# Kernel optimization log

Measured on AMD Instinct MI355X. Metric: run time of the kernel, lower is better.

Reference implementation:

```python
"""One layer of a bidirectional hybrid encoder trunk with parallel head groups (Hymba-style).

Per layer:
  h   = RMSNorm(x)
  p   = h @ W_in, with columns partitioned among the two head groups of the mixing width
  A   = HGRN2 head group: bidirectional gated linear recurrence with state expansion,
        forget gate f = lb + (1 - lb) * sigmoid(W_f h) (separate forward / backward gates),
        S_t = diag(f_t) S_{t-1} + (1 - f_t) i_t^T, o_t = S_t^T q_t, evaluated chunkwise;
        fwd + bwd summed, per-head RMSNorm, SiLU output gate
  B   = multi-head latent attention: low-rank compressed q and kv, decoupled shared rotary key,
        per-head QK RMSNorm, dense bidirectional softmax attention over 128-query blocks
  x   = x + W_out [A ; B]
  x   = x + W_down relu(W_up RMSNorm(x))^2

Inputs:  x (BATCH, SEQ, D_MODEL) float32, positions (BATCH, SEQ) int32, weights (leading DEPTH axis).
Output:  (BATCH, SEQ, D_MODEL).
"""
import jax, jax.numpy as jnp
from jax import lax

D_MODEL = 1024
BATCH = 32
SEQ = 2048
DEPTH = 1

NORM_EPS = 1e-6
HG_HEADS = 4
HG_DK = 128
HG_DV = 128
HG_F = HG_HEADS * HG_DK
HG_WIDTH = HG_HEADS * HG_DV
HG_CHUNK = 64
MLA_HEADS = 4
MLA_NOPE = 128
MLA_ROPE = 64
MLA_V = 128
MLA_QK = MLA_NOPE + MLA_ROPE
Q_LORA = 384
KV_LORA = 256
MLA_WIDTH = MLA_HEADS * MLA_V
ROPE_THETA = 10000.0
Q_BLOCK = 128
D_MIX = HG_WIDTH + MLA_WIDTH
D_FF = 4 * D_MODEL
IN_SIZES = (HG_F, HG_F, HG_F, HG_WIDTH, HG_WIDTH, Q_LORA, KV_LORA, MLA_ROPE)
D_IN = HG_F * 3 + HG_WIDTH * 2 + Q_LORA + KV_LORA + MLA_ROPE


def rms_norm(t, gain):
    tf = t.astype(jnp.float32)
    y = tf * lax.rsqrt(jnp.mean(tf * tf, axis=-1, keepdims=True) + NORM_EPS)
    return (y * gain.astype(jnp.float32)).astype(t.dtype)


def apply_rope(t, cos, sin):
    half = t.shape[-1] // 2
    t1, t2 = t[..., :half], t[..., half:]
    cos = cos.astype(t.dtype)
    sin = sin.astype(t.dtype)
    return jnp.concatenate([t1 * cos - t2 * sin, t2 * cos + t1 * sin], axis=-1)


def rope_tables(positions):
    inv_freq = ROPE_THETA ** (-jnp.arange(0, MLA_ROPE, 2, dtype=jnp.float32) / MLA_ROPE)
    ang = positions.astype(jnp.float32)[..., None] * inv_freq
    return jnp.cos(ang), jnp.sin(ang)


def hgrn2_direction(q, k, v, log_f):
    """Chunkwise gated linear recurrence along axis 1 (in order of increasing index).
    q, k, log_f: (B, S, H, Dk); v: (B, S, H, Dv); all float32. Returns (B, S, H, Dv)."""
    b_, s_, h_, dk = q.shape
    dv = v.shape[-1]
    nc = s_ // HG_CHUNK

    def to_chunks(t):
        return t.reshape(b_, nc, HG_CHUNK, h_, t.shape[-1]).transpose(1, 0, 3, 2, 4)

    order_mask = jnp.tril(jnp.ones((HG_CHUNK, HG_CHUNK), dtype=bool))

    def step(state, inp):
        q_c, k_c, v_c, g_c = inp
        b = jnp.cumsum(g_c, axis=2)
        o_inter = jnp.einsum('bhtd,bhde->bhte', q_c * jnp.exp(b), state)
        diff = b[:, :, :, None, :] - b[:, :, None, :, :]
        decay = jnp.exp(jnp.where(order_mask[:, :, None], diff, -jnp.inf))
        scores = jnp.einsum('bhtsd,bhsd->bhts', q_c[:, :, :, None, :] * decay, k_c)
        o_intra = jnp.einsum('bhts,bhse->bhte', scores, v_c)
        b_last = b[:, :, -1:, :]
        new_state = (jnp.exp(b_last[:, :, 0, :, None]) * state
                     + jnp.einsum('bhsd,bhse->bhde', k_c * jnp.exp(b_last - b), v_c))
        return new_state, o_inter + o_intra

    state0 = jnp.zeros((b_, h_, dk, dv), jnp.float32)
    _, o = lax.scan(step, state0, (to_chunks(q), to_chunks(k), to_chunks(v), to_chunks(log_f)))
    return o.transpose(1, 0, 3, 2, 4).reshape(b_, s_, h_, dv)


def hgrn2_group(q_lin, ff_lin, fb_lin, i_lin, g_lin, lb, out_gain):
    """Bidirectional HGRN2 head group. lb: (2, HG_F) lower bounds for fwd / bwd gates."""
    b_, s_, _ = q_lin.shape
    dtype = q_lin.dtype
    heads_k = lambda t: t.astype(jnp.float32).reshape(b_, s_, HG_HEADS, HG_DK)
    q = heads_k(q_lin)
    v = i_lin.astype(jnp.float32).reshape(b_, s_, HG_HEADS, HG_DV)

    def gate(logit, lb_dir):
        f = lb_dir + (1.0 - lb_dir) * jax.nn.sigmoid(logit.astype(jnp.float32))
        return heads_k(jnp.log(f)), heads_k(1.0 - f)

    logf_f, k_f = gate(ff_lin, lb[0])
    logf_b, k_b = gate(fb_lin, lb[1])
    flip = lambda t: jnp.flip(t, axis=1)
    o_fwd = hgrn2_direction(q, k_f, v, logf_f)
    o_bwd = flip(hgrn2_direction(flip(q), flip(k_b), flip(v), flip(logf_b)))
    o = rms_norm(o_fwd + o_bwd, out_gain)
    o = o.reshape(b_, s_, HG_WIDTH) * jax.nn.silu(g_lin.astype(jnp.float32))
    return o.astype(dtype)


def blocked_attention(q, k, v):
    """Dense bidirectional softmax attention swept over 128-query blocks.
    q, k: (B, S, H, Dqk); v: (B, S, H, Dv). Returns (B, S, H, Dv)."""
    b_, s_, h_, d_ = q.shape
    nb = s_ // Q_BLOCK
    qb = (q * (MLA_QK ** -0.5)).reshape(b_, nb, Q_BLOCK, h_, d_).transpose(1, 0, 2, 3, 4)

    def one_block(qi):
        s = jnp.einsum('bqhd,bkhd->bhqk', qi, k).astype(jnp.float32)
        p = jax.nn.softmax(s, axis=-1).astype(v.dtype)
        return jnp.einsum('bhqk,bkhe->bqhe', p, v)

    o = lax.map(one_block, qb)
    return o.transpose(1, 0, 2, 3, 4).reshape(b_, s_, h_, v.shape[-1])


def mla_group(c_q, c_kv, k_rope, cos, sin, g_cq, w_q_up, g_ckv, w_kv_up, g_q_norm, g_k_norm, g_out):
    b_, s_, _ = c_q.shape
    q = (rms_norm(c_q, g_cq) @ w_q_up).reshape(b_, s_, MLA_HEADS, MLA_QK)
    kv = (rms_norm(c_kv, g_ckv) @ w_kv_up).reshape(b_, s_, MLA_HEADS, MLA_NOPE + MLA_V)
    k_nope, v = kv[..., :MLA_NOPE], kv[..., MLA_NOPE:]
    k_pe = jnp.broadcast_to(k_rope[:, :, None, :], (b_, s_, MLA_HEADS, MLA_ROPE))
    k = jnp.concatenate([k_nope, k_pe], axis=-1)
    q = rms_norm(q, g_q_norm)
    k = rms_norm(k, g_k_norm)
    cos_h, sin_h = cos[:, :, None, :], sin[:, :, None, :]
    q = jnp.concatenate([q[..., :MLA_NOPE], apply_rope(q[..., MLA_NOPE:], cos_h, sin_h)], axis=-1)
    k = jnp.concatenate([k[..., :MLA_NOPE], apply_rope(k[..., MLA_NOPE:], cos_h, sin_h)], axis=-1)
    o = blocked_attention(q, k, v).reshape(b_, s_, MLA_WIDTH)
    return rms_norm(o, g_out)


def setup_inputs(seed: int = 0) -> dict:
    key = jax.random.key(seed)
    ks = jax.random.split(key, 20)
    f32 = jnp.float32
    nrm = lambda k, shape, fan_in: jax.random.normal(k, shape, f32) * (fan_in ** -0.5)
    gain = lambda k, shape: 1.0 + 0.1 * jax.random.normal(k, shape, f32)
    x = jax.random.normal(ks[0], (BATCH, SEQ, D_MODEL), f32)
    offsets = jax.random.randint(ks[1], (BATCH, 1), 0, 512, dtype=jnp.int32)
    positions = jnp.arange(SEQ, dtype=jnp.int32)[None, :] + offsets
    return {
        'x': x,
        'positions': positions,
        'g_mix_norm': gain(ks[2], (DEPTH, D_MODEL)),
        'w_in': nrm(ks[3], (DEPTH, D_MODEL, D_IN), D_MODEL),
        'lb_param': jax.random.normal(ks[4], (2, DEPTH + 1, HG_F), f32),
        'g_hgrn_out': gain(ks[5], (DEPTH, HG_HEADS, HG_DV)),
        'g_cq': gain(ks[6], (DEPTH, Q_LORA)),
        'w_q_up': nrm(ks[7], (DEPTH, Q_LORA, MLA_HEADS * MLA_QK), Q_LORA),
        'g_ckv': gain(ks[8], (DEPTH, KV_LORA)),
        'w_kv_up': nrm(ks[9], (DEPTH, KV_LORA, MLA_HEADS * (MLA_NOPE + MLA_V)), KV_LORA),
        'g_q_norm': gain(ks[10], (DEPTH, MLA_QK)),
        'g_k_norm': gain(ks[11], (DEPTH, MLA_QK)),
        'g_mla_out': gain(ks[12], (DEPTH, MLA_WIDTH)),
        'w_out': nrm(ks[13], (DEPTH, D_MIX, D_MODEL), D_MIX),
        'g_ffn_norm': gain(ks[14], (DEPTH, D_MODEL)),
        'w_up': nrm(ks[15], (DEPTH, D_MODEL, D_FF), D_MODEL),
        'w_down': nrm(ks[16], (DEPTH, D_FF, D_MODEL), D_FF),
    }


def reference(x, positions, g_mix_norm, w_in, lb_param, g_hgrn_out, g_cq, w_q_up, g_ckv,
              w_kv_up, g_q_norm, g_k_norm, g_mla_out, w_out, g_ffn_norm, w_up, w_down):
    cos, sin = rope_tables(positions)
    lb_table = jnp.cumsum(jax.nn.softmax(lb_param.astype(jnp.float32), axis=1), axis=1)
    for layer in range(DEPTH):
        h = rms_norm(x, g_mix_norm[layer])
        proj = h @ w_in[layer]
        parts = []
        start = 0
        for size in IN_SIZES:
            parts.append(proj[..., start:start + size])
            start += size
        q_hg, ff_hg, fb_hg, i_hg, g_hg, c_q, c_kv, k_rope = parts
        o_a = hgrn2_group(q_hg, ff_hg, fb_hg, i_hg, g_hg, lb_table[:, layer], g_hgrn_out[layer])
        o_b = mla_group(c_q, c_kv, k_rope, cos, sin, g_cq[layer], w_q_up[layer], g_ckv[layer],
                        w_kv_up[layer], g_q_norm[layer], g_k_norm[layer], g_mla_out[layer])
        x = x + jnp.concatenate([o_a, o_b], axis=-1) @ w_out[layer]
        hf = rms_norm(x, g_ffn_norm[layer]) @ w_up[layer]
        x = x + jnp.square(jax.nn.relu(hf)) @ w_down[layer]
    return x
```

## Files before the change

### kernel.hip

```cpp
#include <hip/hip_runtime.h>
#include <hip/hip_cooperative_groups.h>
#include <cstdio>
#include <cstdint>

#define LAS __attribute__((address_space(3)))
typedef unsigned short bf16_t;
typedef short bf16x8 __attribute__((ext_vector_type(8)));
typedef short s16x4 __attribute__((ext_vector_type(4)));
typedef float f32x4 __attribute__((ext_vector_type(4)));
typedef float f32x16 __attribute__((ext_vector_type(16)));
typedef unsigned u32x4 __attribute__((ext_vector_type(4)));
typedef unsigned u32x2 __attribute__((ext_vector_type(2)));
typedef _Float16 h16x2 __attribute__((ext_vector_type(2)));

constexpr int BATCH = 32, SEQ = 2048, DM = 1024, M = BATCH * SEQ;
constexpr int DIN = 3264, DINP = 3328, DFF = 4096;
constexpr int C_Q = 0, C_FF = 512, C_I = 1536, C_G = 2048, C_CQ = 2560, C_CKV = 2944, C_KR = 3200;
constexpr int QLORA = 384, KVLORA = 256, NQ = 768, NKV = 1024;
constexpr float EPS = 1e-6f;
constexpr float QSCALE = 0.07216878364870322f * 1.4426950408889634f;

constexpr size_t MiB = 1u << 20;
constexpr size_t WS_CTL = 0;
constexpr size_t WS_RS0 = 1 * MiB, WS_RS1 = WS_RS0 + 256 * 1024, WS_LBT = WS_RS1 + 256 * 1024;
constexpr size_t WS_COS = 2 * MiB, WS_SIN = 10 * MiB;
constexpr size_t WS_WIN = 18 * MiB, WS_WQ = 25 * MiB, WS_WKV = 26 * MiB, WS_WOUT = 27 * MiB, WS_WUP = 29 * MiB, WS_WDN = 37 * MiB;
constexpr size_t WS_GQT = WS_LBT + 4096, WS_GKT = WS_GQT + 1024, WS_GHT = WS_GKT + 1024;
constexpr size_t WS_SSQ1 = 45 * MiB;
constexpr size_t WS_XB = 46 * MiB;
constexpr size_t WS_X1B = 718 * MiB;
constexpr size_t WS_PROJ = 174 * MiB;
constexpr size_t WS_HB = 174 * MiB;
constexpr size_t WS_MIX = 590 * MiB;
constexpr size_t WS_Q = 718 * MiB, WS_K = 814 * MiB, WS_V = 910 * MiB;
constexpr size_t WS_SSQP = 974 * MiB;
constexpr size_t WS_SSQA = 976 * MiB;
constexpr size_t WS_END = 977 * MiB;

__device__ __forceinline__ unsigned f2bf(float f) { unsigned u = __builtin_bit_cast(unsigned, f); return (u + 0x7fffu + ((u >> 16) & 1u)) >> 16; }
__device__ __forceinline__ unsigned pk2(float lo, float hi) { return f2bf(lo) | (f2bf(hi) << 16); }
__device__ __forceinline__ float bf2f(unsigned short b) { return __builtin_bit_cast(float, (unsigned)b << 16); }
__device__ __forceinline__ float bflo(unsigned w) { return __builtin_bit_cast(float, w << 16); }
__device__ __forceinline__ float bfhi(unsigned w) { return __builtin_bit_cast(float, w & 0xffff0000u); }
__device__ __forceinline__ float wave_sum(float v) {
#pragma unroll
    for (int o = 1; o < 64; o <<= 1) v += __shfl_xor(v, o);
    return v;
}
__device__ __forceinline__ int lane_id() { int l; asm volatile("v_mbcnt_lo_u32_b32 %0, -1, 0\n\tv_mbcnt_hi_u32_b32 %0, -1, %0" : "=v"(l)); return l; }
__device__ __forceinline__ float dpp_sum8(float v) {
    v += __builtin_bit_cast(float, __builtin_amdgcn_update_dpp(0, __builtin_bit_cast(int, v), 0xB1, 0xF, 0xF, true));
    v += __builtin_bit_cast(float, __builtin_amdgcn_update_dpp(0, __builtin_bit_cast(int, v), 0x4E, 0xF, 0xF, true));
    v += __builtin_bit_cast(float, __builtin_amdgcn_update_dpp(0, __builtin_bit_cast(int, v), 0x141, 0xF, 0xF, true));
    return v;
}
typedef float f32x2_t __attribute__((ext_vector_type(2))); typedef __bf16 bf16x2_t __attribute__((ext_vector_type(2)));
__device__ __forceinline__ unsigned cvtpk(float lo, float hi) { f32x2_t v = {lo, hi}; bf16x2_t b = __builtin_convertvector(v, bf16x2_t); return __builtin_bit_cast(unsigned, b); }
__device__ __forceinline__ unsigned cvt_pk_bf16(float lo, float hi) { unsigned r; asm volatile("v_cvt_pk_bf16_f32 %0, %1, %2" : "=v"(r) : "v"(lo), "v"(hi)); return r; }

namespace pg8 {
#define PG8_LAS __attribute__((address_space(3)))
constexpr int BM = 256, BK = 64, HALF = 128, HTB = HALF * BK * 2, STAGE_BYTES = 8 * HTB, NXCD = 8, WGM = 8;
__host__ __device__ __forceinline__ int lds_byte(int r, int c) { const int st = (r >> 4) * 2 + (c >> 5), rr = r & 15, cc = c & 31, ob = rr * 64 + cc * 2; return st * 1024 + (ob ^ (((ob >> 9) & 1) << 5)); }
__host__ __device__ __forceinline__ void stage_rc(int b, int& R, int& C) { const int st = b / 1024, sb = b % 1024, swz = sb ^ (((sb >> 9) & 1) << 5); R = (st >> 1) * 16 + swz / 64; C = (st & 1) * 32 + (swz % 64) / 2; }
__host__ __device__ __forceinline__ int perm32(int rho) { const int n = rho >> 4, i = rho & 15; return 8 * (i >> 2) + 4 * n + (i & 3); }
struct Unit { int pm, pn; };
struct Gemm { const bf16_t* A; const bf16_t* Bt; int M, N, K, lda; };
struct StaticOrder {
    int nM, nN, nwg, G, c;
    __host__ __device__ __forceinline__ void init(int M_, int N_, int G_, int c_) { nM = M_ / BM; nN = N_ / BM; nwg = nM * nN; G = G_; c = c_; }
    __host__ __device__ __forceinline__ bool next(int i, Unit& u) const {
        const long L = (long)i * G + c; if (L >= nwg) return false;
        int wgid = (int)L; { const int q = nwg / NXCD, r = nwg % NXCD, xcd = wgid % NXCD, off = wgid / NXCD; wgid = (xcd < r ? xcd * (q + 1) : r * (q + 1) + (xcd - r) * q) + off; }
        const int nig = WGM * nN, gid = wgid / nig, fm = gid * WGM, gsz = (nM - fm) < WGM ? (nM - fm) : WGM;
        u.pm = fm + ((wgid % nig) % gsz); u.pn = (wgid % nig) / gsz; return true;
    }
    __device__ __forceinline__ void a_ready(const Unit&) const {}
    __device__ __forceinline__ void done(const Unit&) const {}
};
typedef f32x4 Acc[2][2][4][2];

struct EpiBf16 {
    static constexpr bool PERM = true, AFTER_DRAIN = false; static constexpr int MIDK = 0;
    bf16_t* O; int ldc;
    __device__ __forceinline__ void operator()(const Acc& acc, const Unit& u, int wr, int wc, int fr, int fq, int ui) const {
        const int row0 = u.pm * BM + wr * 64 + fr, col0 = u.pn * BM + wc * 32 + 8 * fq;
#pragma unroll
        for (int ai = 0; ai < 2; ++ai)
#pragma unroll
            for (int m = 0; m < 4; ++m) { bf16_t* rowp = O + (size_t)(row0 + ai * HALF + m * 16) * ldc + col0;
#pragma unroll
                for (int bj = 0; bj < 2; ++bj) { const f32x4 v0 = acc[ai][bj][m][0], v1 = acc[ai][bj][m][1];
                    u32x4 w; w.x = cvt_pk_bf16(v0[0], v0[1]); w.y = cvt_pk_bf16(v0[2], v0[3]); w.z = cvt_pk_bf16(v1[0], v1[1]); w.w = cvt_pk_bf16(v1[2], v1[3]);
                    *(u32x4*)(rowp + bj * HALF) = w; } }
    }
};
struct EpiProj {
    static constexpr bool PERM = true, AFTER_DRAIN = false; static constexpr int MIDK = 0;
    bf16_t* O; int ldc; const PG8_LAS float* rsT; const float* lbt; float* ssqp; int Mrows; PG8_LAS float* red;
    __device__ __forceinline__ void operator()(const Acc& acc, const Unit& u, int wr, int wc, int fr, int fq, int ui) const {
        const int row0 = u.pm * BM + wr * 64 + fr, col0 = u.pn * BM + wc * 32 + 8 * fq;
        const bool gate = (u.pn >= 2 && u.pn < 6), stat = (u.pn >= 10);
        f32x4 lb[2][2];
#pragma unroll
        for (int bj = 0; bj < 2; ++bj)
#pragma unroll
            for (int n = 0; n < 2; ++n) lb[bj][n] = gate ? *(const f32x4*)(lbt + (col0 - 512) + bj * HALF + 4 * n) : (f32x4){0.f, 0.f, 0.f, 0.f};
#pragma unroll
        for (int ai = 0; ai < 2; ++ai)
#pragma unroll
            for (int m = 0; m < 4; ++m) { const int row = row0 + ai * HALF + m * 16; const float r = rsT[ui * BM + ai * HALF + wr * 64 + m * 16 + fr]; bf16_t* rowp = O + (size_t)row * ldc + col0; float sq[2];
#pragma unroll
                for (int bj = 0; bj < 2; ++bj) { f32x4 v0 = acc[ai][bj][m][0] * r, v1 = acc[ai][bj][m][1] * r; u32x4 w;
                    sq[bj] = ((v0[0] * v0[0] + v0[1] * v0[1]) + (v0[2] * v0[2] + v0[3] * v0[3])) + ((v1[0] * v1[0] + v1[1] * v1[1]) + (v1[2] * v1[2] + v1[3] * v1[3]));
                    if (gate) {
#pragma unroll
                        for (int e = 0; e < 4; ++e) { const float s0 = __builtin_amdgcn_rcpf(1.f + __builtin_amdgcn_exp2f(-1.4426950408889634f * v0[e])), s1 = __builtin_amdgcn_rcpf(1.f + __builtin_amdgcn_exp2f(-1.4426950408889634f * v1[e]));
                            v0[e] = __builtin_amdgcn_logf(lb[bj][0][e] + (1.f - lb[bj][0][e]) * s0); v1[e] = __builtin_amdgcn_logf(lb[bj][1][e] + (1.f - lb[bj][1][e]) * s1); }
                        h16x2 a = {(_Float16)v0[0], (_Float16)v0[1]}, b = {(_Float16)v0[2], (_Float16)v0[3]}, c = {(_Float16)v1[0], (_Float16)v1[1]}, d = {(_Float16)v1[2], (_Float16)v1[3]};
                        w.x = __builtin_bit_cast(unsigned, a); w.y = __builtin_bit_cast(unsigned, b); w.z = __builtin_bit_cast(unsigned, c); w.w = __builtin_bit_cast(unsigned, d);
                    } else { w.x = cvt_pk_bf16(v0[0], v0[1]); w.y = cvt_pk_bf16(v0[2], v0[3]); w.z = cvt_pk_bf16(v1[0], v1[1]); w.w = cvt_pk_bf16(v1[2], v1[3]); }
                    *(u32x4*)(rowp + bj * HALF) = w; }
                if (stat) { sq[0] += __shfl_xor(sq[0], 16); sq[0] += __shfl_xor(sq[0], 32); sq[1] += __shfl_xor(sq[1], 16); sq[1] += __shfl_xor(sq[1], 32);
                    if (fq == 0) { PG8_LAS float* rp = red + (ai * HALF + wr * 64 + m * 16 + fr) * 8 + wc * 2; rp[0] = sq[0]; rp[1] = sq[1]; } } }
        if (stat) {
            asm volatile("s_waitcnt lgkmcnt(0)" ::: "memory"); __builtin_amdgcn_s_barrier(); asm volatile("" ::: "memory");
            const int t = (wr * 4 + wc) * 64 + fq * 16 + fr;
            if (t < 256) { const f32x4 q0 = *(const PG8_LAS f32x4*)(red + t * 8), q1 = *(const PG8_LAS f32x4*)(red + t * 8 + 4);
                float* dst = ssqp + (size_t)((u.pn - 10) * 2) * Mrows + u.pm * BM + t; dst[0] = (q0[0] + q0[2]) + (q1[0] + q1[2]); dst[Mrows] = (q0[1] + q0[3]) + (q1[1] + q1[3]); }
            asm volatile("s_waitcnt lgkmcnt(0)" ::: "memory"); __builtin_amdgcn_s_barrier(); asm volatile("" ::: "memory");
        }
    }
};
struct EpiQ {
    static constexpr bool PERM = true, AFTER_DRAIN = false; static constexpr int MIDK = 0;
    bf16_t* Q; const PG8_LAS float* rsT; const float* gq; const float* cosT; const float* sinT; PG8_LAS float* red;
    __device__ __forceinline__ void operator()(const Acc& acc, const Unit& u, int wr, int wc, int fr, int fq, int ui) const {
        const int h = u.pn, cl = wc * 32 + 8 * fq, ic = 4 * wc + fq;
        f32x4 cs[2][4], sn[2][4];
        if (wc < 2) {
#pragma unroll
            for (int ai = 0; ai < 2; ++ai)
#pragma unroll
                for (int m = 0; m < 4; ++m) { const size_t row = (size_t)(u.pm * BM + ai * HALF + wr * 64 + m * 16 + fr);
                    cs[ai][m] = *(const f32x4*)(cosT + row * 32 + 4 * ic); sn[ai][m] = *(const f32x4*)(sinT + row * 32 + 4 * ic); }
        }
        const f32x4 g00 = *(const f32x4*)(gq + cl), g01 = *(const f32x4*)(gq + cl + 4), g10 = *(const f32x4*)(gq + 128 + cl), g11 = *(const f32x4*)(gq + 128 + cl + 4);
#pragma unroll
        for (int ai = 0; ai < 2; ++ai)
#pragma unroll
            for (int m = 0; m < 4; ++m) { float s = 0.f;
#pragma unroll
                for (int bj = 0; bj < 2; ++bj)
#pragma unroll
                    for (int n = 0; n < 2; ++n) { const f32x4 v = acc[ai][bj][m][n]; s += (v[0] * v[0] + v[1] * v[1]) + (v[2] * v[2] + v[3] * v[3]); }
                s += __shfl_xor(s, 16); s += __shfl_xor(s, 32);
                if (fq == 0) red[(ai * HALF + wr * 64 + m * 16 + fr) * 4 + wc] = s; }
        asm volatile("s_waitcnt lgkmcnt(0)" ::: "memory"); __builtin_amdgcn_s_barrier(); asm volatile("" ::: "memory");
#pragma unroll
        for (int ai = 0; ai < 2; ++ai)
#pragma unroll
            for (int m = 0; m < 4; ++m) { const int rowl = ai * HALF + wr * 64 + m * 16 + fr, row = u.pm * BM + rowl;
                const f32x4 q4 = *(const PG8_LAS f32x4*)(red + rowl * 4); const float ssx = (q4[0] + q4[1]) + (q4[2] + q4[3]);
                const float rs = rsT[ui * BM + rowl];
                const float sc = rs * __builtin_amdgcn_rsqf(rs * rs * ssx * (1.f / 192.f) + 1e-6f);
                bf16_t* dst = Q + ((size_t)((row >> 11) * 4 + h) * 2048 + (row & 2047)) * 192 + cl;
                { const f32x4 v0 = acc[ai][0][m][0] * sc * g00, v1 = acc[ai][0][m][1] * sc * g01; u32x4 w; w.x = cvt_pk_bf16(v0[0], v0[1]); w.y = cvt_pk_bf16(v0[2], v0[3]); w.z = cvt_pk_bf16(v1[0], v1[1]); w.w = cvt_pk_bf16(v1[2], v1[3]); *(u32x4*)dst = w; }
                if (wc < 2) { const f32x4 t1 = acc[ai][1][m][0] * sc * g10, t2 = acc[ai][1][m][1] * sc * g11;
                    const f32x4 o1 = t1 * cs[ai][m] - t2 * sn[ai][m], o2 = t2 * cs[ai][m] + t1 * sn[ai][m];
                    u32x4 w; w.x = cvt_pk_bf16(o1[0], o1[1]); w.y = cvt_pk_bf16(o1[2], o1[3]); w.z = cvt_pk_bf16(o2[0], o2[1]); w.w = cvt_pk_bf16(o2[2], o2[3]); *(u32x4*)(dst + 128) = w; } }
    }
};
struct EpiKV {
    static constexpr bool PERM = true, AFTER_DRAIN = false; static constexpr int MIDK = 0;
    bf16_t* K; bf16_t* V; const bf16_t* proj; int ldp; int ckr; const PG8_LAS float* rsT; const PG8_LAS float* skT; const float* gk; const float* cosT; const float* sinT; PG8_LAS float* red;
    __device__ __forceinline__ void operator()(const Acc& acc, const Unit& u, int wr, int wc, int fr, int fq, int ui) const {
        const int h = u.pn, cl = wc * 32 + 8 * fq, ic = 4 * wc + fq;
#pragma unroll
        for (int ai = 0; ai < 2; ++ai)
#pragma unroll
            for (int m = 0; m < 4; ++m) { float s = 0.f;
#pragma unroll
                for (int n = 0; n < 2; ++n) { const f32x4 v = acc[ai][0][m][n]; s += (v[0] * v[0] + v[1] * v[1]) + (v[2] * v[2] + v[3] * v[3]); }
                s += __shfl_xor(s, 16); s += __shfl_xor(s, 32);
                if (fq == 0) red[(ai * HALF + wr * 64 + m * 16 + fr) * 4 + wc] = s; }
        const f32x4 g0 = *(const f32x4*)(gk + cl), g1 = *(const f32x4*)(gk + cl + 4);
        f32x4 gr0 = {0.f, 0.f, 0.f, 0.f}, gr1 = {0.f, 0.f, 0.f, 0.f};
        if (wc < 2) { gr0 = *(const f32x4*)(gk + 128 + 8 * ic); gr1 = *(const f32x4*)(gk + 128 + 8 * ic + 4); }
        asm volatile("s_waitcnt lgkmcnt(0)" ::: "memory"); __builtin_amdgcn_s_barrier(); asm volatile("" ::: "memory");
#pragma unroll
        for (int ai = 0; ai < 2; ++ai) {
            u32x4 kr[4]; f32x4 cs[4], sn[4];
            if (wc < 2) {
#pragma unroll
                for (int m = 0; m < 4; ++m) { const size_t row = (size_t)(u.pm * BM + ai * HALF + wr * 64 + m * 16 + fr);
                    kr[m] = *(const u32x4*)(proj + row * ldp + ckr + 8 * ic); cs[m] = *(const f32x4*)(cosT + row * 32 + 4 * ic); sn[m] = *(const f32x4*)(sinT + row * 32 + 4 * ic); }
            }
#pragma unroll
            for (int m = 0; m < 4; ++m) { const int rowl = ai * HALF + wr * 64 + m * 16 + fr, row = u.pm * BM + rowl;
                const f32x4 q4 = *(const PG8_LAS f32x4*)(red + rowl * 4); const float ssk = (q4[0] + q4[1]) + (q4[2] + q4[3]);
                const float rsc = rsT[ui * BM + rowl], skr = skT[ui * BM + rowl];
                const float r = __builtin_amdgcn_rsqf((rsc * rsc * ssk + skr) * (1.f / 192.f) + 1e-6f);
                const size_t tok = (size_t)((row >> 11) * 4 + h) * 2048 + (row & 2047);
                bf16_t* kd = K + tok * 192; bf16_t* vd = V + tok * 128;
                { const float sc = rsc * r; const f32x4 v0 = acc[ai][0][m][0] * sc * g0, v1 = acc[ai][0][m][1] * sc * g1; u32x4 w; w.x = cvt_pk_bf16(v0[0], v0[1]); w.y = cvt_pk_bf16(v0[2], v0[3]); w.z = cvt_pk_bf16(v1[0], v1[1]); w.w = cvt_pk_bf16(v1[2], v1[3]); *(u32x4*)(kd + cl) = w; }
                { const f32x4 v0 = acc[ai][1][m][0] * rsc, v1 = acc[ai][1][m][1] * rsc; u32x4 w; w.x = cvt_pk_bf16(v0[0], v0[1]); w.y = cvt_pk_bf16(v0[2], v0[3]); w.z = cvt_pk_bf16(v1[0], v1[1]); w.w = cvt_pk_bf16(v1[2], v1[3]); *(u32x4*)(vd + cl) = w; }
                if (wc < 2) { const f32x4 t1 = (f32x4){bflo(kr[m].x), bfhi(kr[m].x), bflo(kr[m].y), bfhi(kr[m].y)} * gr0 * r, t2 = (f32x4){bflo(kr[m].z), bfhi(kr[m].z), bflo(kr[m].w), bfhi(kr[m].w)} * gr1 * r;
                    const f32x4 o1 = t1 * cs[m] - t2 * sn[m], o2 = t2 * cs[m] + t1 * sn[m];
                    u32x4 w; w.x = cvt_pk_bf16(o1[0], o1[1]); w.y = cvt_pk_bf16(o1[2], o1[3]); w.z = cvt_pk_bf16(o2[0], o2[1]); w.w = cvt_pk_bf16(o2[2], o2[3]); *(u32x4*)(kd + 128 + 8 * ic) = w; } }
        }
    }
};
struct EpiUp {
    static constexpr bool PERM = true, AFTER_DRAIN = false; static constexpr int MIDK = 0;
    bf16_t* O; int ldc; const PG8_LAS float* rsT;
    __device__ __forceinline__ void operator()(const Acc& acc, const Unit& u, int wr, int wc, int fr, int fq, int ui) const {
        const int row0 = u.pm * BM + wr * 64 + fr, col0 = u.pn * BM + wc * 32 + 8 * fq;
#pragma unroll
        for (int ai = 0; ai < 2; ++ai)
#pragma unroll
            for (int m = 0; m < 4; ++m) { const int row = row0 + ai * HALF + m * 16; const float r = rsT[ui * BM + ai * HALF + wr * 64 + m * 16 + fr]; bf16_t* rowp = O + (size_t)row * ldc + col0;
#pragma unroll
                for (int bj = 0; bj < 2; ++bj) { f32x4 v0 = acc[ai][bj][m][0] * r, v1 = acc[ai][bj][m][1] * r;
#pragma unroll
                    for (int e = 0; e < 4; ++e) { const float a = fmaxf(v0[e], 0.f), b = fmaxf(v1[e], 0.f); v0[e] = a * a; v1[e] = b * b; }
                    u32x4 w; w.x = cvt_pk_bf16(v0[0], v0[1]); w.y = cvt_pk_bf16(v0[2], v0[3]); w.z = cvt_pk_bf16(v1[0], v1[1]); w.w = cvt_pk_bf16(v1[2], v1[3]);
                    *(u32x4*)(rowp + bj * HALF) = w; } }
    }
};
struct EpiResid {
    static constexpr bool PERM = false, AFTER_DRAIN = false; static constexpr int MIDK = 0;
    const float* base; float* out; int ldc;
    __device__ __forceinline__ void operator()(const Acc& acc, const Unit& u, int wr, int wc, int fr, int fq, int ui) const {
        const int row0 = u.pm * BM + wr * 64 + fr, col0 = u.pn * BM + wc * 32 + 4 * fq;
#pragma unroll
        for (int ai = 0; ai < 2; ++ai)
#pragma unroll
            for (int m = 0; m < 4; ++m) { const size_t off = (size_t)(row0 + ai * HALF + m * 16) * ldc + col0;
#pragma unroll
                for (int bj = 0; bj < 2; ++bj)
#pragma unroll
                    for (int n = 0; n < 2; ++n) { const f32x4 bs = *(const f32x4*)(base + off + bj * HALF + n * 16); *(f32x4*)(out + off + bj * HALF + n * 16) = bs + acc[ai][bj][m][n]; } }
    }
};

struct EpiResidBf {
    static constexpr bool PERM = false, AFTER_DRAIN = false; static constexpr int MIDK = 0;
    const bf16_t* xb; float* out; int ldc;
    __device__ __forceinline__ void operator()(const Acc& acc, const Unit& u, int wr, int wc, int fr, int fq, int ui) const {
        const int row0 = u.pm * BM + wr * 64 + fr, col0 = u.pn * BM + wc * 32 + 4 * fq;
        u32x2 w[2][4][2][2];
#pragma unroll
        for (int ai = 0; ai < 2; ++ai)
#pragma unroll
            for (int m = 0; m < 4; ++m) { const size_t off = (size_t)(row0 + ai * HALF + m * 16) * ldc + col0;
#pragma unroll
                for (int bj = 0; bj < 2; ++bj)
#pragma unroll
                    for (int n = 0; n < 2; ++n) w[ai][m][bj][n] = *(const u32x2*)(xb + off + bj * HALF + n * 16); }
        __builtin_amdgcn_sched_barrier(0);
#pragma unroll
        for (int ai = 0; ai < 2; ++ai) {
#pragma unroll
            for (int m = 0; m < 4; ++m) { const size_t off = (size_t)(row0 + ai * HALF + m * 16) * ldc + col0;
#pragma unroll
                for (int bj = 0; bj < 2; ++bj)
#pragma unroll
                    for (int n = 0; n < 2; ++n) { const u32x2 ww = w[ai][m][bj][n]; const f32x4 bs = {bflo(ww.x), bfhi(ww.x), bflo(ww.y), bfhi(ww.y)}; *(f32x4*)(out + off + bj * HALF + n * 16) = bs + acc[ai][bj][m][n]; } }
        }
    }
};
struct EpiResidX1 {
    static constexpr bool PERM = false, AFTER_DRAIN = false; static constexpr int MIDK = 8;
    const bf16_t* base; bf16_t* xb; float* ssq; int ldc; int Mrows; PG8_LAS float* red; const PG8_LAS float* rsb;
    __device__ __forceinline__ void mid(Acc& acc, int ui, int wr, int fr) const {
#pragma unroll
        for (int ai = 0; ai < 2; ++ai)
#pragma unroll
            for (int m = 0; m < 4; ++m) { const float r = rsb[ui * BM + ai * HALF + wr * 64 + m * 16 + fr];
#pragma unroll
                for (int bj = 0; bj < 2; ++bj)
#pragma unroll
                    for (int n = 0; n < 2; ++n) acc[ai][bj][m][n] *= r; }
    }
    __device__ __forceinline__ void operator()(const Acc& acc, const Unit& u, int wr, int wc, int fr, int fq, int ui) const {
        const int row0 = u.pm * BM + wr * 64 + fr, col0 = u.pn * BM + wc * 32 + 4 * fq;
        u32x2 xr[2][4][2][2];
#pragma unroll
        for (int ai = 0; ai < 2; ++ai)
#pragma unroll
            for (int m = 0; m < 4; ++m) { const size_t off = (size_t)(row0 + ai * HALF + m * 16) * ldc + col0;
#pragma unroll
                for (int bj = 0; bj < 2; ++bj)
#pragma unroll
                    for (int n = 0; n < 2; ++n) xr[ai][m][bj][n] = *(const u32x2*)(base + off + bj * HALF + n * 16); }
        __builtin_amdgcn_sched_barrier(0);
#pragma unroll
        for (int ai = 0; ai < 2; ++ai) {
#pragma unroll
            for (int m = 0; m < 4; ++m) { const size_t off = (size_t)(row0 + ai * HALF + m * 16) * ldc + col0; float s = 0.f;
#pragma unroll
                for (int bj = 0; bj < 2; ++bj)
#pragma unroll
                    for (int n = 0; n < 2; ++n) { const u32x2 xw = xr[ai][m][bj][n]; const f32x4 v = (f32x4){bflo(xw.x), bfhi(xw.x), bflo(xw.y), bfhi(xw.y)} + acc[ai][bj][m][n];
                        u32x2 w; w.x = cvt_pk_bf16(v[0], v[1]); w.y = cvt_pk_bf16(v[2], v[3]); *(u32x2*)(xb + off + bj * HALF + n * 16) = w;
                        s += (v[0] * v[0] + v[1] * v[1]) + (v[2] * v[2] + v[3] * v[3]); }
                s += __shfl_xor(s, 16); s += __shfl_xor(s, 32);
                if (fq == 0) red[(ai * HALF + wr * 64 + m * 16 + fr) * 4 + wc] = s; }
        }
        asm volatile("s_waitcnt lgkmcnt(0)" ::: "memory"); __builtin_amdgcn_s_barrier(); asm volatile("" ::: "memory");
        const int t = (wr * 4 + wc) * 64 + fq * 16 + fr;
        if (t < 256) { const f32x4 q = *(const PG8_LAS f32x4*)(red + t * 4); ssq[(size_t)u.pn * Mrows + u.pm * BM + t] = (q[0] + q[1]) + (q[2] + q[3]); }
        asm volatile("s_waitcnt lgkmcnt(0)" ::: "memory"); __builtin_amdgcn_s_barrier(); asm volatile("" ::: "memory");
    }
};
template <class Epi, class Sched, bool ALIGN_EPI = false, bool SP2 = false>
__device__ __forceinline__ void gemm_phase(PG8_LAS unsigned char* lds, const Gemm g, const Sched& S, const Epi& E, int wv) {
    int lane = lane_id(); asm volatile("" : "+v"(lane));
    const int wid = wv, tid = wv * 64 + lane, wr = wid >> 2, wc = wid & 3, fr = lane & 15, fq = lane >> 4;
    const int K = g.K, nt = K / BK, lda = g.lda;
    unsigned voffA[2], voffB[2];
#pragma unroll
    for (int i = 0; i < 2; ++i) { int R, C; stage_rc(tid * 16 + i * 8192, R, C); const int Rb = Epi::PERM ? ((R & ~31) + perm32(R & 31)) : R;
        voffA[i] = (unsigned)(R * lda + C) * 2u; voffB[i] = (unsigned)(Rb * K + C) * 2u; }
    const size_t kstep = (size_t)(BK * 2);
    const size_t hstepA = (size_t)HALF * lda * 2, hstepB = (size_t)HALF * K * 2;
    const size_t tstepA = 2 * hstepA, tstepB = 2 * hstepB;
    const unsigned ldsw = (unsigned)wid * 1024u;
    const int aoff = lds_byte(wr * 64 + fr, fq * 8), boff = lds_byte(wc * 32 + fr, fq * 8);
#define PG8_SA(b, h) (((b) * 2 + (h)) * HTB)
#define PG8_SB(b, h) ((4 + (b) * 2 + (h)) * HTB)
#define PG8_STAGE(bufoff, gbase, voff) do { _Pragma("unroll") for (int _i = 0; _i < 2; ++_i) \
        __builtin_amdgcn_global_load_lds((const unsigned*)((const char*)(gbase) + (voff)[_i]), (PG8_LAS unsigned*)(lds + (bufoff) + ldsw + _i * 8192), 16, 0, 0); } while (0)
#define PG8_LDA(dst, b, h) do { _Pragma("unroll") for (int m = 0; m < 4; ++m) _Pragma("unroll") for (int k = 0; k < 2; ++k) dst[m][k] = *(const PG8_LAS bf16x8*)(lds + PG8_SA(b, h) + aoff + m * 2048 + k * 1024); } while (0)
#define PG8_LDB(dst, b, h) do { _Pragma("unroll") for (int n = 0; n < 2; ++n) _Pragma("unroll") for (int k = 0; k < 2; ++k) dst[n][k] = *(const PG8_LAS bf16x8*)(lds + PG8_SB(b, h) + boff + n * 2048 + k * 1024); } while (0)
#define PG8_MMA(ai, bj, At, Bt) do { __builtin_amdgcn_s_setprio(1); _Pragma("unroll") for (int m = 0; m < 4; ++m) _Pragma("unroll") for (int n = 0; n < 2; ++n) _Pragma("unroll") for (int k = 0; k < 2; ++k) \
        acc[ai][bj][m][n] = __builtin_amdgcn_mfma_f32_16x16x32_bf16(Bt[n][k], At[m][k], acc[ai][bj][m][n], 0, 0, 0); __builtin_amdgcn_s_setprio(0); } while (0)
#define PG8_WAIT_V(n) asm volatile("s_waitcnt vmcnt(" #n ")" ::: "memory")
#define PG8_WAIT_L(n) asm volatile("s_waitcnt lgkmcnt(" #n ")" ::: "memory")
#define PG8_BAR __builtin_amdgcn_s_barrier()
#define PG8_SCHED __builtin_amdgcn_sched_barrier(0)
    Unit cur, nxt; int ui = 0;
    if (!S.next(0, cur)) return;
    Acc acc;
#pragma unroll
    for (int a = 0; a < 2; ++a)
#pragma unroll
        for (int b = 0; b < 2; ++b)
#pragma unroll
            for (int m = 0; m < 4; ++m)
#pragma unroll
                for (int n = 0; n < 2; ++n) acc[a][b][m][n] = (f32x4){0.f, 0.f, 0.f, 0.f};
    bf16x8 At[4][2], B0[2][2], B1[2][2];
    const char* cA = (const char*)g.A + (size_t)cur.pm * tstepA; const char* cB = (const char*)g.Bt + (size_t)cur.pn * tstepB;
    S.a_ready(cur);
    if constexpr (SP2) {
        PG8_STAGE(PG8_SB(0, 0), cB, voffB); PG8_STAGE(PG8_SB(0, 1), cB + hstepB, voffB); PG8_STAGE(PG8_SA(0, 0), cA, voffA); PG8_STAGE(PG8_SA(0, 1), cA + hstepA, voffA);
        if (wr == 1) PG8_BAR;
        PG8_WAIT_V(2); PG8_BAR;
        PG8_STAGE(PG8_SB(1, 0), cB + kstep, voffB); PG8_STAGE(PG8_SA(1, 0), cA + kstep, voffA); PG8_STAGE(PG8_SB(1, 1), cB + hstepB + kstep, voffB);
        PG8_WAIT_V(6); PG8_BAR;
    } else {
        PG8_STAGE(PG8_SB(0, 0), cB, voffB); PG8_STAGE(PG8_SA(0, 0), cA, voffA); PG8_STAGE(PG8_SB(0, 1), cB + hstepB, voffB); PG8_STAGE(PG8_SA(0, 1), cA + hstepA, voffA);
        if (wr == 1) PG8_BAR;
        PG8_WAIT_V(4); PG8_BAR;
        PG8_STAGE(PG8_SB(1, 0), cB + kstep, voffB); PG8_STAGE(PG8_SA(1, 0), cA + kstep, voffA); PG8_STAGE(PG8_SB(1, 1), cB + hstepB + kstep, voffB);
        PG8_WAIT_V(6); PG8_BAR;
    }
    for (;;) {
        const bool has_next = S.next(ui + 1, nxt);
        const char* nA = has_next ? (const char*)g.A + (size_t)nxt.pm * tstepA : cA; const char* nB = has_next ? (const char*)g.Bt + (size_t)nxt.pn * tstepB : cB;
#pragma nounroll
        for (int t = 0; t < nt; t += 2) {
            const bool last = (t == nt - 2);
            const char* a1 = cA + (size_t)(t + 1) * kstep;
            const char* a2 = last ? nA : cA + (size_t)(t + 2) * kstep; const char* b2 = last ? nB : cB + (size_t)(t + 2) * kstep;
            const char* a3 = a2 + kstep; const char* b3 = b2 + kstep;
            if (last && has_next) S.a_ready(nxt);
            if constexpr (SP2) {
            PG8_LDB(B0, 0, 0); PG8_LDB(B1, 0, 1); PG8_SCHED; PG8_LDA(At, 0, 0); PG8_STAGE(PG8_SA(1, 1), a1 + hstepA, voffA);
            PG8_WAIT_V(8); PG8_WAIT_L(0); PG8_BAR; PG8_MMA(0, 0, At, B0); PG8_MMA(0, 1, At, B1); PG8_BAR; PG8_SCHED;
            PG8_LDA(At, 0, 1); PG8_STAGE(PG8_SB(0, 0), b2, voffB); PG8_STAGE(PG8_SB(0, 1), b2 + hstepB, voffB); PG8_STAGE(PG8_SA(0, 0), a2, voffA);
            PG8_WAIT_V(8); PG8_WAIT_L(0); PG8_BAR; PG8_MMA(1, 0, At, B0); PG8_MMA(1, 1, At, B1); PG8_BAR; PG8_SCHED;
            PG8_LDB(B0, 1, 0); PG8_LDB(B1, 1, 1); PG8_SCHED; PG8_LDA(At, 1, 0); PG8_STAGE(PG8_SA(0, 1), a2 + hstepA, voffA);
            PG8_WAIT_V(8); PG8_WAIT_L(0); PG8_BAR; PG8_MMA(0, 0, At, B0); PG8_MMA(0, 1, At, B1); PG8_BAR; PG8_SCHED;
            PG8_LDA(At, 1, 1); PG8_STAGE(PG8_SB(1, 0), b3, voffB); PG8_STAGE(PG8_SB(1, 1), b3 + hstepB, voffB); PG8_STAGE(PG8_SA(1, 0), a3, voffA);
            PG8_WAIT_V(8); PG8_WAIT_L(0); PG8_BAR; PG8_MMA(1, 0, At, B0); PG8_MMA(1, 1, At, B1); PG8_BAR; PG8_SCHED;
            if constexpr (Epi::MIDK > 0) { if (t + 2 == Epi::MIDK) { E.mid(acc, ui, wr, fr); PG8_SCHED; } }
            } else {
            PG8_LDB(B0, 0, 0); PG8_SCHED; PG8_LDA(At, 0, 0); PG8_STAGE(PG8_SA(1, 1), a1 + hstepA, voffA);
            PG8_WAIT_L(8); PG8_BAR; PG8_WAIT_L(0); PG8_MMA(0, 0, At, B0); PG8_BAR; PG8_SCHED;
            PG8_LDB(B1, 0, 1); PG8_STAGE(PG8_SB(0, 0), b2, voffB);
            PG8_BAR; PG8_WAIT_L(0); PG8_MMA(0, 1, At, B1); PG8_BAR;
            PG8_LDA(At, 0, 1); PG8_STAGE(PG8_SA(0, 0), a2, voffA);
            PG8_BAR; PG8_WAIT_L(0); PG8_MMA(1, 0, At, B0); PG8_BAR; PG8_SCHED;
            PG8_STAGE(PG8_SB(0, 1), b2 + hstepB, voffB);
            PG8_WAIT_V(6); PG8_BAR; PG8_MMA(1, 1, At, B1); PG8_BAR;
            PG8_LDB(B0, 1, 0); PG8_SCHED; PG8_LDA(At, 1, 0); PG8_STAGE(PG8_SA(0, 1), a2 + hstepA, voffA);
            PG8_WAIT_L(8); PG8_BAR; PG8_WAIT_L(0); PG8_MMA(0, 0, At, B0); PG8_BAR; PG8_SCHED;
            PG8_LDB(B1, 1, 1); PG8_STAGE(PG8_SB(1, 0), b3, voffB);
            PG8_BAR; PG8_WAIT_L(0); PG8_MMA(0, 1, At, B1); PG8_BAR;
            PG8_LDA(At, 1, 1); PG8_STAGE(PG8_SA(1, 0), a3, voffA);
            PG8_BAR; PG8_WAIT_L(0); PG8_MMA(1, 0, At, B0); PG8_BAR; PG8_SCHED;
            PG8_STAGE(PG8_SB(1, 1), b3 + hstepB, voffB);
            PG8_WAIT_V(6); PG8_BAR; PG8_MMA(1, 1, At, B1); PG8_BAR;
            }
        }
        if constexpr (ALIGN_EPI) { if (wr == 0) PG8_BAR; }
        if constexpr (!Epi::AFTER_DRAIN) { E(acc, cur, wr, wc, fr, fq, ui); S.done(cur); }
        if (!has_next) break;
#pragma unroll
        for (int a = 0; a < 2; ++a)
#pragma unroll
            for (int b = 0; b < 2; ++b)
#pragma unroll
                for (int m = 0; m < 4; ++m)
#pragma unroll
                    for (int n = 0; n < 2; ++n) acc[a][b][m][n] = (f32x4){0.f, 0.f, 0.f, 0.f};
        cur = nxt; cA = nA; cB = nB; ++ui;
        if constexpr (ALIGN_EPI) { if (wr == 1) PG8_BAR; }
    }
    PG8_WAIT_V(0);
    if constexpr (!ALIGN_EPI) { if (wr == 0) PG8_BAR; }
    PG8_BAR;
#undef PG8_SA
#undef PG8_SB
#undef PG8_STAGE
#undef PG8_LDA
#undef PG8_LDB
#undef PG8_MMA
#undef PG8_WAIT_V
#undef PG8_WAIT_L
#undef PG8_BAR
#undef PG8_SCHED
}
}

namespace att {
constexpr int DQK = 192, DV = 128, NW = 8, QBLK = 32, KVBLK = 64;
constexpr int SHM_V = KVBLK * DV * 2, SHM_K = KVBLK * DQK * 2, SHM_ATTN = 2 * SHM_V + 2 * SHM_K + NW * 64 * 4;
constexpr float THRL = 11.5f;
#define KSWZ(row, colB) ((row) * 384 + ((colB) ^ ((((row) >> 1) & 7) << 4)))
#define SBAR() __builtin_amdgcn_sched_barrier(0)
__device__ __forceinline__ int crow(int r, int hi) { return (r & 3) + 8 * (r >> 2) + 4 * hi; }
__device__ __forceinline__ void partialSM(f32x16& p0, f32x16& p1, float& m_reg, float& mn, float& alpha) {
    float pmax = p0[0];
#pragma unroll
    for (int r = 1; r < 16; ++r) pmax = fmaxf(pmax, p0[r]);
#pragma unroll
    for (int r = 0; r < 16; ++r) pmax = fmaxf(pmax, p1[r]);
    { auto rr = __builtin_amdgcn_permlane32_swap(__float_as_uint(pmax), __float_as_uint(pmax), false, false);
      pmax = fmaxf(__uint_as_float(rr[0]), __uint_as_float(rr[1])); }
    if (__builtin_expect(__all(pmax - m_reg <= THRL), 1)) { mn = m_reg; alpha = 1.f; }
    else { mn = fmaxf(m_reg, pmax); alpha = __builtin_amdgcn_exp2f(m_reg - mn); m_reg = mn; }
#pragma unroll
    for (int r = 0; r < 16; ++r) p0[r] = p0[r] - mn;
#pragma unroll
    for (int r = 0; r < 16; ++r) p1[r] = p1[r] - mn;
#pragma unroll
    for (int r = 0; r < 16; ++r) p0[r] = __builtin_amdgcn_exp2f(p0[r]);
}
__device__ __forceinline__ void finishSM(f32x16& p0, f32x16& p1, float alpha, float& l_reg, bf16x8& pa0, bf16x8& pa1, bf16x8& pa2, bf16x8& pa3) {
#pragma unroll
    for (int r = 0; r < 16; ++r) p1[r] = __builtin_amdgcn_exp2f(p1[r]);
    float ps = 0;
#pragma unroll
    for (int r = 0; r < 16; ++r) ps += p0[r];
#pragma unroll
    for (int r = 0; r < 16; ++r) ps += p1[r];
    { auto rr = __builtin_amdgcn_permlane32_swap(__float_as_uint(ps), __float_as_uint(ps), false, false);
      ps = __uint_as_float(rr[0]) + __uint_as_float(rr[1]); }
    l_reg = l_reg * alpha + ps;
#define PK4(P, BASE, OUT) do { unsigned a0 = cvt_pk_bf16(P[BASE + 0], P[BASE + 1]), a1 = cvt_pk_bf16(P[BASE + 2], P[BASE + 3]);   \
    unsigned b0 = cvt_pk_bf16(P[BASE + 4], P[BASE + 5]), b1 = cvt_pk_bf16(P[BASE + 6], P[BASE + 7]);                              \
    auto r0 = __builtin_amdgcn_permlane32_swap(a0, b0, false, false); auto r1 = __builtin_amdgcn_permlane32_swap(a1, b1, false, false); \
    u32x4 w = {r0[0], r1[0], r0[1], r1[1]}; OUT = __builtin_bit_cast(bf16x8, w); } while (0)
    PK4(p0, 0, pa0); PK4(p0, 8, pa1); PK4(p1, 0, pa2); PK4(p1, 8, pa3);
#undef PK4
}
__device__ __forceinline__ void qkt(f32x16& p0, f32x16& p1, const char* Ks, const bf16x8* qr, int r32, int hi) {
    p0 = f32x16{}; p1 = f32x16{};
    const char* k0p = Ks + KSWZ(r32, 0); const char* k1p = Ks + KSWZ(32 + r32, 0);
    const int key = ((r32 >> 1) & 7) << 4;
    bf16x8 ka[2], kb[2];
#define KRD(d0, slot) do { const int cb_ = (((d0) * 16 + hi * 8) * 2) ^ key; ka[slot] = *reinterpret_cast<const bf16x8*>(k0p + cb_); kb[slot] = *reinterpret_cast<const bf16x8*>(k1p + cb_); } while (0)
    KRD(0, 0); KRD(1, 1);
#pragma unroll
    for (int d0 = 0; d0 < 12; ++d0) {
        const bf16x8 a = ka[d0 & 1], b = kb[d0 & 1];
        p0 = __builtin_amdgcn_mfma_f32_32x32x16_bf16(a, qr[d0], p0, 0, 0, 0);
        p1 = __builtin_amdgcn_mfma_f32_32x32x16_bf16(b, qr[d0], p1, 0, 0, 0);
        if (d0 + 2 < 12) KRD(d0 + 2, d0 & 1);
    }
#undef KRD
}
__device__ __forceinline__ int v_st(int k, int c) { const int kk = (k & ~0xC) | ((k & 4) << 1) | ((k & 8) >> 1); return ((kk >> 3) * 4 + (c >> 5)) * 512 + ((kk & 7) * 32 + (c & 31)) * 2; }
__device__ __forceinline__ int v_rd_base(int lane) { return ((lane & 3) << 3) | (((lane >> 2) & 3) << 6) | (((lane >> 4) & 1) << 5) | (((lane >> 5) & 1) << 8); }
constexpr int v_rd_off(int d0, int ks, int half) { return d0 * 512 + ks * 4096 + half * 2048; }
template <int OFF> __device__ __forceinline__ s16x4 tr_read(int vb) {
    s16x4 r; asm volatile("ds_read_b64_tr_b16 %0, %1 offset:%2" : "=&v"(r) : "v"(vb), "i"(OFF) : "memory"); return r;
}
#define PKLH(L, H) (bf16x8){L[0], L[1], L[2], L[3], H[0], H[1], H[2], H[3]}
template <int D0> __device__ __forceinline__ void pv_one(f32x16& od, int vb, bf16x8 pa0, bf16x8 pa1, bf16x8 pa2, bf16x8 pa3) {
    const s16x4 l0 = tr_read<v_rd_off(D0, 0, 0)>(vb), h0 = tr_read<v_rd_off(D0, 0, 1)>(vb), l1 = tr_read<v_rd_off(D0, 1, 0)>(vb), h1 = tr_read<v_rd_off(D0, 1, 1)>(vb);
    const s16x4 l2 = tr_read<v_rd_off(D0, 2, 0)>(vb), h2 = tr_read<v_rd_off(D0, 2, 1)>(vb), l3 = tr_read<v_rd_off(D0, 3, 0)>(vb), h3 = tr_read<v_rd_off(D0, 3, 1)>(vb);
    asm volatile("s_waitcnt lgkmcnt(0)" ::: "memory"); SBAR();
    od = __builtin_amdgcn_mfma_f32_32x32x16_bf16(pa0, PKLH(l0, h0), od, 0, 0, 0);
    od = __builtin_amdgcn_mfma_f32_32x32x16_bf16(pa1, PKLH(l1, h1), od, 0, 0, 0);
    od = __builtin_amdgcn_mfma_f32_32x32x16_bf16(pa2, PKLH(l2, h2), od, 0, 0, 0);
    od = __builtin_amdgcn_mfma_f32_32x32x16_bf16(pa3, PKLH(l3, h3), od, 0, 0, 0);
}
__device__ __forceinline__ void pv_d0(f32x16* o, int vb, bf16x8 pa0, bf16x8 pa1, bf16x8 pa2, bf16x8 pa3) {
    pv_one<0>(o[0], vb, pa0, pa1, pa2, pa3); pv_one<1>(o[1], vb, pa0, pa1, pa2, pa3); pv_one<2>(o[2], vb, pa0, pa1, pa2, pa3); pv_one<3>(o[3], vb, pa0, pa1, pa2, pa3);
}
#define PK4S(P, BASE, OUT) do { unsigned a0 = cvt_pk_bf16(P[BASE + 0], P[BASE + 1]), a1 = cvt_pk_bf16(P[BASE + 2], P[BASE + 3]);   \
    unsigned b0 = cvt_pk_bf16(P[BASE + 4], P[BASE + 5]), b1 = cvt_pk_bf16(P[BASE + 6], P[BASE + 7]);                              \
    auto r0 = __builtin_amdgcn_permlane32_swap(a0, b0, false, false); auto r1 = __builtin_amdgcn_permlane32_swap(a1, b1, false, false); \
    u32x4 w = {r0[0], r1[0], r0[1], r1[1]}; OUT = __builtin_bit_cast(bf16x8, w); } while (0)
template <bool FIN>
__device__ __forceinline__ void seg_x(f32x16& n0, f32x16& n1, const LAS char* Ks, const bf16x8* qr, const LAS char* ql, int r32, int hi,
                                      f32x16& f0, f32x16& f1, float alpha, float& l_reg, bf16x8& pa0, bf16x8& pa1, bf16x8& pa2, bf16x8& pa3) {
    n0 = f32x16{}; n1 = f32x16{};
    const LAS char* k0p = Ks + r32 * 384;
    const int key = ((r32 >> 1) & 7) << 4;
    bf16x8 ka[2], kb[2]; float ps = 0.f;
#define KRD(d0, slot) do { const int cb_ = (((d0) * 16 + hi * 8) * 2) ^ key; ka[slot] = *reinterpret_cast<const LAS bf16x8*>(k0p + cb_); kb[slot] = *reinterpret_cast<const LAS bf16x8*>(k0p + 32 * 384 + cb_); } while (0)
    KRD(0, 0); KRD(1, 1); SBAR();
    bf16x8 qlv = qr[0];
#pragma unroll
    for (int d0 = 0; d0 < 12; ++d0) {
        const bf16x8 qv = (d0 < 8) ? qr[d0 < 8 ? d0 : 0] : qlv;
        n0 = __builtin_amdgcn_mfma_f32_32x32x16_bf16(ka[d0 & 1], qv, n0, 0, 0, 0);
        n1 = __builtin_amdgcn_mfma_f32_32x32x16_bf16(kb[d0 & 1], qv, n1, 0, 0, 0);
        SBAR();
        if (d0 + 2 < 12) KRD(d0 + 2, d0 & 1);
        if (d0 + 1 >= 8 && d0 + 1 < 12) qlv = *reinterpret_cast<const LAS bf16x8*>(ql + (d0 + 1 - 8) * 1024);
        if constexpr (FIN) {
            if (d0 < 4) {
#pragma unroll
                for (int r = 0; r < 4; ++r) f1[4 * d0 + r] = __builtin_amdgcn_exp2f(f1[4 * d0 + r]);
            } else if (d0 == 4) {
#pragma unroll
                for (int r = 0; r < 16; ++r) ps += f0[r];
            } else if (d0 == 5) {
#pragma unroll
                for (int r = 0; r < 16; ++r) ps += f1[r];
            } else if (d0 == 6) {
                auto rr = __builtin_amdgcn_permlane32_swap(__float_as_uint(ps), __float_as_uint(ps), false, false);
                ps = __uint_as_float(rr[0]) + __uint_as_float(rr[1]); l_reg = l_reg * alpha + ps;
            } else if (d0 == 7) { PK4S(f0, 0, pa0); } else if (d0 == 8) { PK4S(f0, 8, pa1); } else if (d0 == 9) { PK4S(f1, 0, pa2); } else if (d0 == 10) { PK4S(f1, 8, pa3); }
        }
        SBAR();
    }
#undef KRD
}
__device__ __forceinline__ void seg_y(f32x16* o, int vb, bf16x8 pa0, bf16x8 pa1, bf16x8 pa2, bf16x8 pa3, f32x16& p0, f32x16& p1, float& m_reg, float& mn, float& alpha) {
    pv_one<0>(o[0], vb, pa0, pa1, pa2, pa3); SBAR();
    { float a = fmaxf(p0[0], p0[1]), b = fmaxf(p0[2], p0[3]);
#pragma unroll
      for (int r = 4; r < 16; r += 2) { a = fmaxf(a, p0[r]); b = fmaxf(b, p0[r + 1]); }
#pragma unroll
      for (int r = 0; r < 16; r += 2) { a = fmaxf(a, p1[r]); b = fmaxf(b, p1[r + 1]); }
      float pmax = fmaxf(a, b);
      auto rr = __builtin_amdgcn_permlane32_swap(__float_as_uint(pmax), __float_as_uint(pmax), false, false);
      pmax = fmaxf(__uint_as_float(rr[0]), __uint_as_float(rr[1]));
      if (__builtin_expect(__all(pmax - m_reg <= THRL), 1)) { mn = m_reg; alpha = 1.f; }
      else { mn = fmaxf(m_reg, pmax); alpha = __builtin_amdgcn_exp2f(m_reg - mn); m_reg = mn; } }
    SBAR();
    pv_one<1>(o[1], vb, pa0, pa1, pa2, pa3); SBAR();
#pragma unroll
    for (int r = 0; r < 16; ++r) { p0[r] = p0[r] - mn; p1[r] = p1[r] - mn; }
    SBAR();
    pv_one<2>(o[2], vb, pa0, pa1, pa2, pa3); SBAR();
#pragma unroll
    for (int r = 0; r < 8; ++r) p0[r] = __builtin_amdgcn_exp2f(p0[r]);
    SBAR();
    pv_one<3>(o[3], vb, pa0, pa1, pa2, pa3); SBAR();
#pragma unroll
    for (int r = 8; r < 16; ++r) p0[r] = __builtin_amdgcn_exp2f(p0[r]);
    SBAR();
}
constexpr int L_K = 0, L_VV = 3 * SHM_K, L_WS = L_VV + 3 * SHM_V, L_QL = L_WS + NW * 64 * 4, ATT_LDS = L_QL + NW * 4096;
__device__ __forceinline__ void attn_chain(const bf16_t* __restrict__ QB, const bf16_t* __restrict__ KBp, const bf16_t* __restrict__ VBp, bf16_t* __restrict__ MIXp, int ldo, float* __restrict__ SSQAp,
                                           int bhs, int qb, int k0, int k1, int seq, int Mrows, char* lds, int wv) {
    int lane0 = lane_id(); asm volatile("" : "+v"(lane0));
    const int wid = wv;
    LAS unsigned char* l3 = (LAS unsigned char*)lds;
    const LAS char* K_lds = (const LAS char*)l3 + L_K;
    float* ws = (float*)(lds + L_WS) + wid * 64; float* li_l = ws; float* al_l = ws + 32;
    bf16x8 qr[8];
#define KSRC(i_) ({ const int p_ = (wid + 8 * (i_)) * 64 + lane, row_ = p_ / 24, cpos_ = p_ - row_ * 24; (unsigned)(row_ * 24 + ((cpos_ & ~7) | ((cpos_ ^ (row_ >> 1)) & 7))) * 16u; })
#define VSRC(i_) ({ const int p16_ = (wid + 8 * (i_)) * 64 + lane, sub_ = p16_ >> 5, idx_ = p16_ & 31, kk_ = (sub_ >> 2) * 8 + (idx_ >> 2), c_ = (sub_ & 3) * 32 + (idx_ & 3) * 8; \
    (unsigned)((((kk_ & ~0xC) | ((kk_ & 4) << 1) | ((kk_ & 8) >> 1))) * DV + c_) * 2u; })
#define DMA_KP(KP, t, kboff) do { const char* kt_ = (const char*)(KP) + (size_t)(t) * SHM_K; \
    _Pragma("unroll") for (int i_ = 0; i_ < 3; ++i_) __builtin_amdgcn_global_load_lds((const unsigned*)(kt_ + KSRC(i_)), (LAS unsigned*)(l3 + L_K + (kboff) + (wid + 8 * i_) * 1024), 16, 0, 0); } while (0)
#define DMA_VP(VP, t, vboff) do { const char* vt_ = (const char*)(VP) + (size_t)(t) * SHM_V; \
    _Pragma("unroll") for (int i_ = 0; i_ < 2; ++i_) __builtin_amdgcn_global_load_lds((const unsigned*)(vt_ + VSRC(i_)), (LAS unsigned*)(l3 + L_VV + (vboff) + (wid + 8 * i_) * 1024), 16, 0, 0); } while (0)
#define DMA_K(t, kboff) DMA_KP(Kh, t, kboff)
#define DMA_V(t, vboff) DMA_VP(Vh, t, vboff)
#define QLOAD(QP) do { const bf16_t* Qw_ = (QP) + (long)(wid * QBLK + r32) * DQK + hi * 8; \
    _Pragma("unroll") for (int d0 = 0; d0 < 8; ++d0) qr[d0] = *reinterpret_cast<const bf16x8*>(Qw_ + d0 * 16); \
    _Pragma("unroll") for (int d0 = 8; d0 < 12; ++d0) __builtin_amdgcn_global_load_lds((const unsigned*)(Qw_ + d0 * 16), (LAS unsigned*)(l3 + L_QL + wid * 4096 + (d0 - 8) * 1024), 16, 0, 0); } while (0)
#define TOP(j, KB) do { if ((j) + 2 >= NT) asm volatile("s_waitcnt vmcnt(0) lgkmcnt(0)" ::: "memory"); else asm volatile("s_waitcnt vmcnt(5) lgkmcnt(0)" ::: "memory"); \
    __builtin_amdgcn_s_barrier(); asm volatile("" ::: "memory"); \
    if ((j) + 2 < NT) DMA_K((j) + 2, (((KB) + 2) % 3) * SHM_K); if ((j) + 1 < NT) DMA_V((j) + 1, (((KB) + 1) % 3) * SHM_V); } while (0)
#define RESC(a) do { if (__any((a) < 1.f)) { if (hi == 0) al_l[r32] = (a); asm volatile("s_waitcnt lgkmcnt(0)" ::: "memory"); \
    _Pragma("unroll") for (int d = 0; d < 4; ++d) _Pragma("unroll") for (int r = 0; r < 16; ++r) o[d][r] *= al_l[crow(r, hi)]; } } while (0)
#define TILE(j, KB, PN0, PN1, MNN, ALN, PF0, PF1, AF) do { TOP(j, KB); \
    seg_x<true>(PN0, PN1, K_lds + (KB) * SHM_K, qr, ql, r32, hi, PF0, PF1, AF, l_reg, pa0, pa1, pa2, pa3); \
    seg_y(o, vb0 + (((KB) + 2) % 3) * SHM_V, pa0, pa1, pa2, pa3, PN0, PN1, m_reg, MNN, ALN); RESC(ALN); } while (0)
    const int NT = seq / KVBLK;
    {
        int lane = lane0; asm volatile("" : "+v"(lane)); const int r32 = lane & 31, hi = lane >> 5;
        const size_t bh0 = (size_t)(16 * k0 + bhs);
        QLOAD(QB + (bh0 * seq + qb * 256) * DQK); DMA_KP(KBp + bh0 * seq * DQK, 0, 0); DMA_VP(VBp + bh0 * seq * DV, 0, 0); DMA_KP(KBp + bh0 * seq * DQK, 1, SHM_K);
    }
    for (int k = k0; k < k1; ++k) {
        const size_t bh = (size_t)(16 * k + bhs); const bool has_next = (k + 1 < k1);
        int lane = lane0; asm volatile("" : "+v"(lane)); const int r32 = lane & 31, hi = lane >> 5;
        const LAS char* ql = (const LAS char*)l3 + L_QL + wid * 4096 + lane * 16;
        const int vb0 = (int)(uintptr_t)(lds + L_VV) + v_rd_base(lane);
        const bf16_t* Kh = KBp + bh * seq * DQK; const bf16_t* Vh = VBp + bh * seq * DV;
        float m_reg = -1e30f, l_reg = 0; f32x16 o[4] = {};
        f32x16 pA0, pA1, pB0, pB1; float mnA, mnB, alA, alB; bf16x8 pa0, pa1, pa2, pa3;
        TOP(0, 0);
        seg_x<false>(pA0, pA1, K_lds, qr, ql, r32, hi, pA0, pA1, 1.f, l_reg, pa0, pa1, pa2, pa3); partialSM(pA0, pA1, m_reg, mnA, alA);
        for (int j = 1; j + 6 < NT; j += 6) {
            TILE(j,     1, pB0, pB1, mnB, alB, pA0, pA1, alA);
            TILE(j + 1, 2, pA0, pA1, mnA, alA, pB0, pB1, alB);
            TILE(j + 2, 0, pB0, pB1, mnB, alB, pA0, pA1, alA);
            TILE(j + 3, 1, pA0, pA1, mnA, alA, pB0, pB1, alB);
            TILE(j + 4, 2, pB0, pB1, mnB, alB, pA0, pA1, alA);
            TILE(j + 5, 0, pA0, pA1, mnA, alA, pB0, pB1, alB);
        }
        const size_t bhn = bh + 16;
        TOP(NT - 1, 1);
        if (has_next) DMA_KP(KBp + bhn * seq * DQK, 0, 0);
        seg_x<true>(pB0, pB1, K_lds + 1 * SHM_K, qr, ql, r32, hi, pA0, pA1, alA, l_reg, pa0, pa1, pa2, pa3);
        asm volatile("" ::: "memory");
        if (has_next) QLOAD(QB + (bhn * seq + qb * 256) * DQK);
        seg_y(o, vb0 + 0 * SHM_V, pa0, pa1, pa2, pa3, pB0, pB1, m_reg, mnB, alB); RESC(alB);
        finishSM(pB0, pB1, alB, l_reg, pa0, pa1, pa2, pa3); SBAR();
        pv_d0(o, vb0 + 1 * SHM_V, pa0, pa1, pa2, pa3);
        if (hi == 0) li_l[r32] = l_reg; asm volatile("s_waitcnt lgkmcnt(0)" ::: "memory");
        float rli[16];
#pragma unroll
        for (int r = 0; r < 16; ++r) rli[r] = __builtin_amdgcn_rcpf(li_l[crow(r, hi)]);
        const int b = (int)(bh >> 2), h = (int)(bh & 3);
        bf16_t* Ow = MIXp + ((size_t)b * seq + qb * 256 + wid * QBLK) * ldo + h * 128;
        float* ssq = SSQAp + (size_t)h * Mrows + (size_t)b * seq + qb * 256;
        float myss = 0.f;
#pragma unroll
        for (int r = 0; r < 16; ++r) { const int orow = crow(r, hi); float sq = 0.f;
#pragma unroll
            for (int d0 = 0; d0 < 4; ++d0) { const float v = o[d0][r] * rli[r]; sq += v * v; Ow[(long)orow * ldo + d0 * 32 + r32] = (bf16_t)f2bf(v); }
            sq = dpp_sum8(sq);
            sq += __builtin_bit_cast(float, __builtin_amdgcn_update_dpp(0, __builtin_bit_cast(int, sq), 0x128, 0xF, 0xF, true));
            sq += __shfl_xor(sq, 16);
            if (r32 == r) myss = sq; }
        if (r32 < 16) ssq[wid * QBLK + crow(r32, hi)] = myss;
        if (has_next) { asm volatile("s_waitcnt lgkmcnt(0)" ::: "memory"); __builtin_amdgcn_s_barrier(); asm volatile("" ::: "memory");
            DMA_VP(VBp + bhn * seq * DV, 0, 0); DMA_KP(KBp + bhn * seq * DQK, 1, SHM_K); }
        else { asm volatile("s_waitcnt vmcnt(0) lgkmcnt(0)" ::: "memory"); __builtin_amdgcn_s_barrier(); asm volatile("" ::: "memory"); }
    }
#undef DMA_K
#undef DMA_V
#undef DMA_KP
#undef DMA_VP
#undef QLOAD
#undef TOP
#undef TILE
#undef RESC
}
}

namespace hg {
using att::crow; using att::v_st; using att::v_rd_base; using att::v_rd_off; using att::tr_read;
constexpr int L_QE = 0, L_QT = 16384, L_KT = 32768, L_OT = 122880  , L_KE = 73728, L_V = 90112, L_P = 106496, L_SEG = 114688  , L_DV = 155648, L_GN = 156160  , L_END = 156672;
__device__ __forceinline__ int swzA(int row, int cb) { return row * 256 + (cb ^ ((row & 15) << 4) ^ (((row >> 4) & 1) << 3)); }
__device__ __forceinline__ int swzB(int row, int cb) { return row * 256 + (cb ^ ((row & 15) << 4)); }
__device__ __forceinline__ int swzP(int row, int cb) { return row * 128 + (cb ^ ((row & 7) << 4)); }
template <int D0> __device__ __forceinline__ void tr_frag4(int vb, bf16x8& f0, bf16x8& f1, bf16x8& f2, bf16x8& f3) {
    const s16x4 l0 = tr_read<v_rd_off(D0, 0, 0)>(vb), h0 = tr_read<v_rd_off(D0, 0, 1)>(vb), l1 = tr_read<v_rd_off(D0, 1, 0)>(vb), h1 = tr_read<v_rd_off(D0, 1, 1)>(vb);
    const s16x4 l2 = tr_read<v_rd_off(D0, 2, 0)>(vb), h2 = tr_read<v_rd_off(D0, 2, 1)>(vb), l3 = tr_read<v_rd_off(D0, 3, 0)>(vb), h3 = tr_read<v_rd_off(D0, 3, 1)>(vb);
    asm volatile("s_waitcnt lgkmcnt(0)" ::: "memory"); SBAR();
    f0 = PKLH(l0, h0); f1 = PKLH(l1, h1); f2 = PKLH(l2, h2); f3 = PKLH(l3, h3);
}
struct Pre { u32x2 q4[4], l4[4], v4[4]; };
__device__ __forceinline__ void load_chunk(Pre& P, const bf16_t* pbase, int h, int dir, int cs, int wid, int lane) {
    const int c4 = 4 * (lane & 31), j0 = 8 * wid + 4 * (lane >> 5);
    const int cq = C_Q + h * 128 + c4, cf = C_FF + dir * 512 + h * 128 + c4, ci = C_I + h * 128 + c4;
#pragma unroll
    for (int i = 0; i < 4; ++i) { const int j = j0 + i, pos = dir ? (64 * cs + 63 - j) : (64 * cs + j); const bf16_t* rp = pbase + (size_t)pos * DINP;
        P.q4[i] = *(const u32x2*)(rp + cq); P.l4[i] = *(const u32x2*)(rp + cf); P.v4[i] = *(const u32x2*)(rp + ci); }
}
__device__ __forceinline__ void stage_c(char* lds, f32x16 (&S)[4], f32x16 (&o)[2]  , _Float16* ofp  , int rstride  , bool second, int eb, int lane_, int part  ) {
    int lane = lane_; asm volatile("" : "+v"(lane));
    const int r32 = lane & 31, hi = lane >> 5;
    _Float16* p0 = ofp + r32 + 4 * hi * rstride;
    const int vbV = (int)(uintptr_t)(lds + L_V) + v_rd_base(lane) + eb * 512, vbK = (int)(uintptr_t)(lds + L_KE) + v_rd_base(lane);
    if (part == 0) {
#pragma unroll
    for (int db = 0; db < 4; ++db)
#pragma unroll
        for (int s = 0; s < 2; ++s) {
            u32x4 sw; sw.x = cvtpk(S[db][8 * s + 0], S[db][8 * s + 1]); sw.y = cvtpk(S[db][8 * s + 2], S[db][8 * s + 3]);
            sw.z = cvtpk(S[db][8 * s + 4], S[db][8 * s + 5]); sw.w = cvtpk(S[db][8 * s + 6], S[db][8 * s + 7]);
            const bf16x8 sf = __builtin_bit_cast(bf16x8, sw);
#pragma unroll
            for (int jb = 0; jb < 2; ++jb) { const int row = 32 * jb + r32, d0 = 32 * db + 16 * s + 4 * hi;
                const u32x2 a0 = *(const u32x2*)(lds + L_QE + swzA(row, d0 * 2)), a1 = *(const u32x2*)(lds + L_QE + swzA(row, (d0 + 8) * 2));
                const u32x4 aw = {a0.x, a0.y, a1.x, a1.y};
                o[jb] = __builtin_amdgcn_mfma_f32_32x32x16_bf16(__builtin_bit_cast(bf16x8, aw), sf, o[jb], 0, 0, 0); }
        }
    return; }
    const float* dv = (const float*)(lds + L_DV) + 4 * hi;
#define KRAW(DB, P) const s16x4 P##l0 = tr_read<v_rd_off(DB, 0, 0)>(vbK), P##h0 = tr_read<v_rd_off(DB, 0, 1)>(vbK), P##l1 = tr_read<v_rd_off(DB, 1, 0)>(vbK), P##h1 = tr_read<v_rd_off(DB, 1, 1)>(vbK), \
                                P##l2 = tr_read<v_rd_off(DB, 2, 0)>(vbK), P##h2 = tr_read<v_rd_off(DB, 2, 1)>(vbK), P##l3 = tr_read<v_rd_off(DB, 3, 0)>(vbK), P##h3 = tr_read<v_rd_off(DB, 3, 1)>(vbK)
#define DVLD(DB, D) f32x4 D[4]; _Pragma("unroll") for (int g = 0; g < 4; ++g) D[g] = *(const f32x4*)(dv + 32 * DB + 8 * g)
#define SSCALE(DB, D) do { _Pragma("unroll") for (int g = 0; g < 4; ++g) { S[DB][4 * g] *= D[g][0]; S[DB][4 * g + 1] *= D[g][1]; S[DB][4 * g + 2] *= D[g][2]; S[DB][4 * g + 3] *= D[g][3]; } } while (0)
#define PFR(jb, ks) (*(const bf16x8*)(lds + L_P + swzP(32 * (jb) + r32, 32 * (ks) + 16 * hi)))
#define MM(A, B, C) C = __builtin_amdgcn_mfma_f32_32x32x16_bf16(A, B, C, 0, 0, 0)
    bf16x8 vf0, vf1, vf2, vf3;
    {
        const s16x4 vl0 = tr_read<v_rd_off(0, 0, 0)>(vbV), vh0 = tr_read<v_rd_off(0, 0, 1)>(vbV), vl1 = tr_read<v_rd_off(0, 1, 0)>(vbV), vh1 = tr_read<v_rd_off(0, 1, 1)>(vbV);
        const s16x4 vl2 = tr_read<v_rd_off(0, 2, 0)>(vbV), vh2 = tr_read<v_rd_off(0, 2, 1)>(vbV), vl3 = tr_read<v_rd_off(0, 3, 0)>(vbV), vh3 = tr_read<v_rd_off(0, 3, 1)>(vbV);
        asm volatile("s_waitcnt lgkmcnt(0)" ::: "memory"); SBAR();
        vf0 = PKLH(vl0, vh0); vf1 = PKLH(vl1, vh1); vf2 = PKLH(vl2, vh2); vf3 = PKLH(vl3, vh3);
        MM(PFR(1, 0), vf0, o[1]); MM(PFR(0, 0), vf0, o[0]); MM(PFR(1, 1), vf1, o[1]); MM(PFR(0, 1), vf1, o[0]); MM(PFR(1, 2), vf2, o[1]); MM(PFR(1, 3), vf3, o[1]);
    }
    SBAR();
    {
        if (second) {
            float* ot = (float*)(lds + L_OT) + 32 * eb + r32 + 4 * hi * 128;
#pragma unroll
            for (int jb = 0; jb < 2; ++jb)
#pragma unroll
                for (int r = 0; r < 16; ++r) ot[(32 * jb + 8 * (r >> 2) + (r & 3)) * 128] = o[jb][r];
        } else {
#pragma unroll
            for (int jb = 0; jb < 2; ++jb)
#pragma unroll
                for (int g = 0; g < 4; ++g) { _Float16* pg = p0 + (32 * jb + 8 * g) * rstride;
#pragma unroll
                    for (int e = 0; e < 4; ++e) pg[e * rstride] = (_Float16)o[jb][4 * g + e];
                    asm volatile("" ::: "memory"); }
        }
        SBAR();
        DVLD(0, d1v);
        KRAW(0, a); KRAW(1, b);
        asm volatile("s_waitcnt lgkmcnt(0)" ::: "memory"); SBAR();
        SSCALE(0, d1v); DVLD(1, d2v);
        MM(PKLH(al0, ah0), vf0, S[0]); SSCALE(1, d2v); MM(PKLH(bl0, bh0), vf0, S[1]); MM(PKLH(al1, ah1), vf1, S[0]); MM(PKLH(bl1, bh1), vf1, S[1]);
        MM(PKLH(al2, ah2), vf2, S[0]); MM(PKLH(bl2, bh2), vf2, S[1]); MM(PKLH(al3, ah3), vf3, S[0]); MM(PKLH(bl3, bh3), vf3, S[1]);
    }
    SBAR();
    {
        DVLD(2, d1v);
        KRAW(2, a); KRAW(3, b);
        asm volatile("s_waitcnt lgkmcnt(0)" ::: "memory"); SBAR();
        SSCALE(2, d1v); DVLD(3, d2v);
        MM(PKLH(al0, ah0), vf0, S[2]); SSCALE(3, d2v); MM(PKLH(bl0, bh0), vf0, S[3]); MM(PKLH(al1, ah1), vf1, S[2]); MM(PKLH(bl1, bh1), vf1, S[3]);
        MM(PKLH(al2, ah2), vf2, S[2]); MM(PKLH(bl2, bh2), vf2, S[3]); MM(PKLH(al3, ah3), vf3, S[2]); MM(PKLH(bl3, bh3), vf3, S[3]);
    }
#undef MM
#undef PFR
#undef KRAW
#undef DVLD
#undef SSCALE
}
__device__ __forceinline__ void hgrn_bh(int b, int h, const bf16_t* proj, bf16_t* MIXp, const float* __restrict__ gain, char* lds, int wv) {
    int lane = lane_id(); asm volatile("" : "+v"(lane));
    const int wid = wv, tid = wv * 64 + lane, dp_ = lane, seg = wid;
    for (int i = tid; i < 8192 / 4; i += 512) ((unsigned*)(lds + L_P))[i] = 0u;
    f32x16 S[4] = {};
    const bf16_t* pbase = proj + (size_t)b * SEQ * DINP;
    float* segtot = (float*)(lds + L_SEG);
    if (tid < 128) ((float*)(lds + L_GN))[tid] = gain[tid];
    Pre pre; load_chunk(pre, pbase, h, 0, 0, wid, lane);
    __syncthreads();
    const int hw = lane >> 5, cq4 = lane & 31, sg16 = 2 * wid + hw;
    const int cB = (8 * cq4) ^ ((wid & 1) << 7) ^ (hw << 6), cA = cB ^ (((wid >> 1) & 1) << 3), rowb = wid * 2048 + hw * 1024;
    const int gV = (cq4 >> 3) * 512 + (cq4 & 7) * 8 + (wid >> 1) * 4096 + hw * 2048 + (wid & 1) * 256;
    const int drow = tid >> 3, dseg = tid & 7;
#define POST_SEGTOT() do { float a0_ = 0.f, a1_ = 0.f, a2_ = 0.f, a3_ = 0.f; \
        _Pragma("unroll") for (int t_ = 0; t_ < 4; ++t_) { const unsigned lx_ = pre.l4[t_].x, ly_ = pre.l4[t_].y; const h16x2 h0_ = __builtin_bit_cast(h16x2, lx_), h1_ = __builtin_bit_cast(h16x2, ly_); \
            a0_ += (float)h0_[0]; a1_ += (float)h0_[1]; a2_ += (float)h1_[0]; a3_ += (float)h1_[1]; } \
        *(f32x4*)(segtot + sg16 * 128 + 4 * cq4) = (f32x4){a0_, a1_, a2_, a3_}; } while (0)
    POST_SEGTOT();
    asm volatile("s_waitcnt lgkmcnt(0)" ::: "memory"); __builtin_amdgcn_s_barrier(); asm volatile("" ::: "memory");
    for (int k = 0; k < 64; ++k) {
        const int i = k >> 1, dir = k & 1, cs = dir ? 31 - i : i; const bool second = (i >= 16);
        const long row0 = (long)b * SEQ + (dir ? 64 * cs + 63 : 64 * cs);
        const int rstride = dir ? -DINP : DINP; const bool mine = ((wid >> 2) == dir);
        _Float16* rawp = (_Float16*)proj + (size_t)row0 * DINP + C_CQ + h * 128 + 32 * (wid & 3);
        f32x16 o[2]; u32x4 gq0, gq1;
        if (second) {
            if (mine) { const _Float16* p0 = rawp + (lane & 31) + 4 * (lane >> 5) * rstride;
#pragma unroll
                for (int jb = 0; jb < 2; ++jb)
#pragma unroll
                    for (int r = 0; r < 16; ++r) o[jb][r] = (float)p0[(32 * jb + 8 * (r >> 2) + (r & 3)) * rstride]; }
            const long grow = row0 + (dir ? -drow : drow); const bf16_t* gp = proj + (size_t)grow * DINP + C_G + h * 128 + 16 * dseg;
            gq0 = *(const u32x4*)gp; gq1 = *(const u32x4*)(gp + 8);
        } else { o[0] = f32x16{}; o[1] = f32x16{}; }
        const int I = wid >> 1;
        f32x4 rr[5];
        { f32x4 a = {0.f, 0.f, 0.f, 0.f};
#pragma unroll
          for (int sg = 0; sg < 16; ++sg) { if ((sg & 3) == 0) rr[sg >> 2] = a; a += *(const f32x4*)(segtot + sg * 128 + 4 * cq4); }
          rr[4] = a; }
        const f32x4 rI = (I == 0) ? rr[0] : (I == 1) ? rr[1] : (I == 2) ? rr[2] : rr[3];
        f32x4 run = rI;
#pragma unroll
        for (int q = 0; q < 3; ++q) { const f32x4 st = *(const f32x4*)(segtot + (4 * I + q) * 128 + 4 * cq4); if (4 * I + q < sg16) run += st; }
        f32x4 eI, eT, rat[4];
#pragma unroll
        for (int c = 0; c < 4; ++c) { eI[c] = __builtin_amdgcn_exp2f(rI[c]); eT[c] = __builtin_amdgcn_exp2f(rr[4][c] - rI[c]);
#pragma unroll
            for (int sg = 0; sg < 4; ++sg) rat[sg][c] = __builtin_amdgcn_exp2f(fminf(rr[sg][c] - rI[c], 0.f)); }
        if (sg16 == 0) { f32x4 d4;
#pragma unroll
            for (int c = 0; c < 4; ++c) d4[c] = __builtin_amdgcn_exp2f(rr[4][c]);
            *(f32x4*)((float*)(lds + L_DV) + 4 * cq4) = d4; }
        f32x4 gE[4], Ef[4], Rf[4];
        { f32x4 E;
#pragma unroll
          for (int c = 0; c < 4; ++c) E[c] = __builtin_amdgcn_exp2f(run[c] - rI[c]);
#pragma unroll
          for (int t = 0; t < 4; ++t) { const unsigned lx = pre.l4[t].x, ly = pre.l4[t].y; const h16x2 h0 = __builtin_bit_cast(h16x2, lx), h1 = __builtin_bit_cast(h16x2, ly);
              gE[t] = (f32x4){__builtin_amdgcn_exp2f((float)h0[0]), __builtin_amdgcn_exp2f((float)h0[1]), __builtin_amdgcn_exp2f((float)h1[0]), __builtin_amdgcn_exp2f((float)h1[1])};
              E = E * gE[t]; Ef[t] = E; }
          f32x4 R;
#pragma unroll
          for (int c = 0; c < 4; ++c) R[c] = fminf(__builtin_amdgcn_rcpf(E[c]), 4.1538374868278621e34f);
          Rf[3] = R; Rf[2] = Rf[3] * gE[3]; Rf[1] = Rf[2] * gE[2]; Rf[0] = Rf[1] * gE[1]; }
#pragma unroll
        for (int t = 0; t < 4; ++t) {
            const f32x4 q = {bflo(pre.q4[t].x), bfhi(pre.q4[t].x), bflo(pre.q4[t].y), bfhi(pre.q4[t].y)};
            const f32x4 qt = q * Ef[t], kI = ((f32x4){1.f, 1.f, 1.f, 1.f} - gE[t]) * Rf[t];
            const f32x4 qe = qt * eI, ke = kI * eT;
            const int aB = (cB ^ (t << 4)) + rowb + t * 256, aA = (cA ^ (t << 4)) + rowb + t * 256, aV = gV + t * 64;
            *(u32x2*)(lds + L_QE + aA) = (u32x2){cvtpk(qe[0], qe[1]), cvtpk(qe[2], qe[3])};
            *(u32x2*)(lds + L_QT + aB) = (u32x2){cvtpk(qt[0], qt[1]), cvtpk(qt[2], qt[3])};
            *(u32x2*)(lds + L_KE + aV) = (u32x2){cvtpk(ke[0], ke[1]), cvtpk(ke[2], ke[3])};
            *(u32x2*)(lds + L_V + aV) = pre.v4[t];
#define KTW(base, SG) do { const f32x4 kv_ = kI * rat[SG]; *(u32x2*)(lds + L_KT + (base) * 256 + aB) = (u32x2){cvtpk(kv_[0], kv_[1]), cvtpk(kv_[2], kv_[3])}; } while (0)
#define KTD(base) do { *(u32x2*)(lds + L_KT + (base) * 256 + aB) = (u32x2){cvtpk(kI[0], kI[1]), cvtpk(kI[2], kI[3])}; } while (0)
            if (I == 0) { KTD(0); KTW(16, 1); KTW(48, 2); KTW(96, 3); }
            else if (I == 1) { KTD(16); KTW(48, 2); KTW(96, 3); }
            else if (I == 2) { KTD(48); KTW(96, 3); }
            else { KTD(96); }
#undef KTW
#undef KTD
        }
        asm volatile("s_waitcnt lgkmcnt(0)" ::: "memory"); __builtin_amdgcn_s_barrier(); asm volatile("" ::: "memory");
        if (k + 1 < 64) { const int k1 = k + 1, i1 = k1 >> 1, d1 = k1 & 1; load_chunk(pre, pbase, h, d1, d1 ? 31 - i1 : i1, wid, lane); }
        if (mine) stage_c(lds, S, o, rawp, rstride, second, wid & 3, lane, 0);
        else for (int blk = (wid & 3); blk < 10; blk += 4) {
            int bi, bjj; if (blk == 0) { bi = 0; bjj = 0; } else if (blk < 3) { bi = 1; bjj = blk - 1; } else if (blk < 6) { bi = 2; bjj = blk - 3; } else { bi = 3; bjj = blk - 6; }
            const int base = (bi == 0) ? 0 : (bi == 1) ? 16 : (bi == 2) ? 48 : 96;
            const int xm = ((lane & 15) << 4), cq4 = 16 * (lane >> 4);
            const char* ap = lds + L_QT + (16 * bi + (lane & 15)) * 256; const char* bp = lds + L_KT + (base + 16 * bjj + (lane & 15)) * 256;
            bf16x8 av[4], bv[4];
#pragma unroll
            for (int ks = 0; ks < 4; ++ks) { const int cb = (64 * ks + cq4) ^ xm; av[ks] = *(const bf16x8*)(ap + cb); bv[ks] = *(const bf16x8*)(bp + cb); }
            f32x4 acc = {0.f, 0.f, 0.f, 0.f};
#pragma unroll
            for (int ks = 0; ks < 4; ++ks) acc = __builtin_amdgcn_mfma_f32_16x16x32_bf16(av[ks], bv[ks], acc, 0, 0, 0);
            const int sl = lane & 15;
#pragma unroll
            for (int r = 0; r < 4; ++r) { const int jl = (lane >> 4) * 4 + r; const float v = (bi != bjj || sl <= jl) ? acc[r] : 0.f;
                *(bf16_t*)(lds + L_P + swzP(16 * bi + jl, (16 * bjj + sl) * 2)) = (bf16_t)(cvtpk(v, v) & 0xffffu); }
        }
        asm volatile("s_waitcnt lgkmcnt(0)" ::: "memory"); __builtin_amdgcn_s_barrier(); asm volatile("" ::: "memory");
        if (mine) stage_c(lds, S, o, rawp, rstride, second, wid & 3, lane, 1);
        if (k + 1 < 64) POST_SEGTOT();
        if (k == 31) asm volatile("s_waitcnt vmcnt(0)" ::: "memory");
        asm volatile("s_waitcnt lgkmcnt(0)" ::: "memory"); __builtin_amdgcn_s_barrier(); asm volatile("" ::: "memory");
        if (second) {
            const float* otp = (const float*)(lds + L_OT) + drow * 128 + 16 * dseg;
            f32x4 v[4]; float ss = 0.f;
#pragma unroll
            for (int q = 0; q < 4; ++q) { v[q] = *(const f32x4*)(otp + 4 * q); ss += (v[q][0] * v[q][0] + v[q][1] * v[q][1]) + (v[q][2] * v[q][2] + v[q][3] * v[q][3]); }
            ss = dpp_sum8(ss);
            const float r = __builtin_amdgcn_rsqf(ss * (1.f / 128.f) + EPS);
            f32x4 gn[4];
#pragma unroll
            for (int q = 0; q < 4; ++q) gn[q] = *(const f32x4*)((const float*)(lds + L_GN) + 16 * dseg + 4 * q);
            const unsigned gw[8] = {gq0.x, gq0.y, gq0.z, gq0.w, gq1.x, gq1.y, gq1.z, gq1.w}; unsigned ow[8];
#pragma unroll
            for (int q = 0; q < 8; ++q) { const float g0 = bflo(gw[q]), g1 = bfhi(gw[q]);
                const float s0 = g0 * __builtin_amdgcn_rcpf(1.f + __builtin_amdgcn_exp2f(-1.4426950408889634f * g0)), s1 = g1 * __builtin_amdgcn_rcpf(1.f + __builtin_amdgcn_exp2f(-1.4426950408889634f * g1));
                ow[q] = cvtpk(v[q >> 1][2 * (q & 1)] * r * gn[q >> 1][2 * (q & 1)] * s0, v[q >> 1][2 * (q & 1) + 1] * r * gn[q >> 1][2 * (q & 1) + 1] * s1); }
            const long grow = row0 + (dir ? -drow : drow); bf16_t* mp = MIXp + (size_t)grow * DM + 512 + h * 128 + 16 * dseg;
            *(u32x4*)mp = (u32x4){ow[0], ow[1], ow[2], ow[3]}; *(u32x4*)(mp + 8) = (u32x4){ow[4], ow[5], ow[6], ow[7]};
        }
    }
    __syncthreads();
}
}

#define XB_TMO      128
#define XB_XCNT(j)  (256  + 64 * (j))
#define XB_XSUB(j)  (1280 + 64 * (j))
#define XB_XGEN(j)  (2304 + 64 * (j))
#define XB_TOP      3328
#define XB_TOPGEN   3392
#define XCD_BAR_WORDS 3456
#define XB_SPIN_CAP (1u << 18)

__device__ __forceinline__ unsigned xb_ld(unsigned* p)              { return __hip_atomic_load(p, __ATOMIC_RELAXED, __HIP_MEMORY_SCOPE_AGENT); }
__device__ __forceinline__ unsigned xb_add(unsigned* p, unsigned v) { return __hip_atomic_fetch_add(p, v, __ATOMIC_RELAXED, __HIP_MEMORY_SCOPE_AGENT); }
__device__ __forceinline__ unsigned xb_xcc_id() { return (unsigned)__builtin_amdgcn_s_getreg((3 << 11) | 20) & 0xFu; }
#define XB_SPIN(cond, bar) do { unsigned _sp = 0; while (cond) { __builtin_amdgcn_s_sleep(1); \
    if ((++_sp & 255u) == 0u) { if (xb_ld(&(bar)[XB_TMO])) break; if (_sp > XB_SPIN_CAP) { atomicAdd(&(bar)[XB_TMO], 1u); break; } } } } while (0)

struct XcdBarrier {
    unsigned* bar; unsigned x;
    volatile LAS unsigned* st;
};

__device__ __forceinline__ XcdBarrier xcd_barrier_post(unsigned* bar, volatile LAS unsigned* st, bool leader  ) {
    XcdBarrier b; b.bar = bar; b.x = xb_xcc_id(); b.st = st;
    if (leader) (void)xb_add(&bar[XB_XCNT(b.x)], 1u);
    return b;
}
__device__ __forceinline__ void xcd_barrier_complete(unsigned* bar, unsigned x, unsigned& nloc, unsigned& nx) {
    const unsigned G = gridDim.x * gridDim.y * gridDim.z;
    unsigned sum, cnt, mine, sp = 0u;
    for (;;) {
        sum = 0u; cnt = 0u; mine = 0u;
#pragma unroll
        for (unsigned j = 0; j < 16; ++j) { const unsigned c = xb_ld(&bar[XB_XCNT(j)]); sum += c; cnt += (c > 0u) ? 1u : 0u; mine = (j == x) ? c : mine; }
        if (sum == G) break;
        __builtin_amdgcn_s_sleep(1);
        if ((++sp & 255u) == 0u) { if (xb_ld(&bar[XB_TMO])) break; if (sp > XB_SPIN_CAP) { atomicAdd(&bar[XB_TMO], 1u); break; } }
    }
    nloc = mine > 0u ? mine : 1u; nx = cnt > 0u ? cnt : 1u;
}

__device__ __forceinline__ void xcd_barrier(const XcdBarrier& b, bool leader  ) {
    asm volatile("s_waitcnt vmcnt(0)" ::: "memory");
    __syncthreads();
    if (leader) {
        unsigned* bar = b.bar;
        __builtin_amdgcn_s_waitcnt(0);
        unsigned nloc = b.st[0], nx = b.st[1];
        if (nloc == 0u) { xcd_barrier_complete(bar, b.x, nloc, nx); b.st[0] = nloc; b.st[1] = nx; }
        const unsigned old = xb_add(&bar[XB_XSUB(b.x)], 1u);
        const unsigned gen = old / nloc;
        if (old + 1u == (gen + 1u) * nloc) {
            __builtin_amdgcn_fence(__ATOMIC_RELEASE, "agent");
            asm volatile("s_waitcnt vmcnt(0)" ::: "memory");
            const unsigned og = xb_add(&bar[XB_TOP], 1u);
            const unsigned tg = og / nx;
            if (og + 1u == (tg + 1u) * nx) xb_add(&bar[XB_TOPGEN], 1u);
            else XB_SPIN(xb_ld(&bar[XB_TOPGEN]) == tg, bar);
            __builtin_amdgcn_fence(__ATOMIC_ACQUIRE, "agent");
            xb_add(&bar[XB_XGEN(b.x)], 1u);
            asm volatile("s_waitcnt vmcnt(0)" ::: "memory");
        } else {
            XB_SPIN(xb_ld(&bar[XB_XGEN(b.x)]) == gen, bar);
            __builtin_amdgcn_fence(__ATOMIC_ACQUIRE, "agent");
            asm volatile("s_waitcnt vmcnt(0)" ::: "memory");
        }
    }
    __syncthreads();
}


constexpr int NWAVES = 8;
constexpr int LDS_BYTES = 160 * 1024;
constexpr int RING_BYTES = 131072, EPI_OFF = RING_BYTES  , TAB_OFF = RING_BYTES + 8192  , MISC_OFF = 160 * 1024 - 1024;
constexpr size_t CTL_ZERO_BYTES = 65536;
struct Args { const float* in[17]; float* out; unsigned char* ws; int ph_lo, ph_hi; };

__device__ __forceinline__ int rope_perm(int cp) { const int i = cp >> 3, j = cp & 7; return (j < 4) ? 4 * i + j : 32 + 4 * i + (j - 4); }
__device__ __forceinline__ void tr_item(const float* W, int ldw, int ksrc0, int srccol, const float* gain, int goff, bf16_t* WT, int Kd, int kd0, int nd0, LAS float* scr, int lane) {
    float wv_[32], gv_[32];
#pragma unroll
    for (int i = 0; i < 32; ++i) { const int kk = 2 * i + (lane >> 5); wv_[i] = (srccol >= 0) ? W[(size_t)(ksrc0 + kk) * ldw + srccol] : 0.f; gv_[i] = gain ? gain[ksrc0 + kk - goff] : 1.f; }
#pragma unroll
    for (int i = 0; i < 32; ++i) { const int kk = 2 * i + (lane >> 5); scr[kk * 33 + (lane & 31)] = wv_[i] * gv_[i]; }
    asm volatile("s_waitcnt lgkmcnt(0)" ::: "memory");
    const int c = lane & 7;
#pragma unroll
    for (int j = 0; j < 4; ++j) { const int n = (lane >> 3) + 8 * j; const LAS float* sp = scr + (8 * c) * 33 + n;
        u32x4 o; o.x = pk2(sp[0 * 33], sp[1 * 33]); o.y = pk2(sp[2 * 33], sp[3 * 33]); o.z = pk2(sp[4 * 33], sp[5 * 33]); o.w = pk2(sp[6 * 33], sp[7 * 33]);
        *(u32x4*)(WT + (size_t)(nd0 + n) * Kd + kd0 + 8 * c) = o; }
    asm volatile("s_waitcnt lgkmcnt(0)" ::: "memory");
}
template <int R>
__device__ __forceinline__ void rows_to_bf16_rs(const float* x0, bf16_t* o0, float* rs0, size_t rstep, int lane) {
    f32x4 v[R][4]; float s[R];
#pragma unroll
    for (int r = 0; r < R; ++r) { const f32x4* xr = (const f32x4*)(x0 + (size_t)r * rstep * DM) + lane;
#pragma unroll
        for (int j = 0; j < 4; ++j) v[r][j] = xr[64 * j]; }
#pragma unroll
    for (int r = 0; r < R; ++r) { float a = 0.f;
#pragma unroll
        for (int j = 0; j < 4; ++j) a += (v[r][j].x * v[r][j].x + v[r][j].y * v[r][j].y) + (v[r][j].z * v[r][j].z + v[r][j].w * v[r][j].w);
        s[r] = a; }
#pragma unroll
    for (int o = 1; o < 64; o <<= 1) {
#pragma unroll
        for (int r = 0; r < R; ++r) s[r] += __shfl_xor(s[r], o); }
#pragma unroll
    for (int r = 0; r < R; ++r) { if (lane == 0) rs0[(size_t)r * rstep] = 1.f / sqrtf(s[r] * (1.f / DM) + EPS);
        u32x2* o8 = (u32x2*)(o0 + (size_t)r * rstep * DM) + lane;
#pragma unroll
        for (int j = 0; j < 4; ++j) { u32x2 w; w.x = cvtpk(v[r][j].x, v[r][j].y); w.y = cvtpk(v[r][j].z, v[r][j].w); o8[64 * j] = w; } }
}
__device__ __forceinline__ void sincos_acc(float ang, float& c, float& s) {
    const double x = (double)ang; const double kq = __builtin_rint(x * 0.6366197723675814); const double y = x - kq * 1.5707963267948966 - kq * 6.123233995736766e-17;
    const double y2 = y * y;
    double sp = -7.6471637318198164759e-13; sp = sp * y2 + 1.6059043836821614599e-10; sp = sp * y2 - 2.5052108385441718775e-8; sp = sp * y2 + 2.7557319223985890653e-6; sp = sp * y2 - 1.9841269841269841270e-4; sp = sp * y2 + 8.3333333333333333333e-3; sp = sp * y2 - 1.6666666666666666667e-1; sp = y + y * y2 * sp;
    double cp = 4.7794773323873852974e-14; cp = cp * y2 - 1.1470745597729724714e-11; cp = cp * y2 + 2.0876756987868098979e-9; cp = cp * y2 - 2.7557319223985890653e-7; cp = cp * y2 + 2.4801587301587301587e-5; cp = cp * y2 - 1.3888888888888888889e-3; cp = cp * y2 + 4.1666666666666666667e-2; cp = cp * y2 - 0.5; cp = 1.0 + y2 * cp;
    const int q = ((int)(long long)kq) & 3;
    const double sv = (q == 0) ? sp : (q == 1) ? cp : (q == 2) ? -sp : -cp;
    const double cv = (q == 0) ? cp : (q == 1) ? -sp : (q == 2) ? -cp : sp;
    c = (float)cv; s = (float)sv;
}

__global__ void __launch_bounds__(NWAVES * 64, 2) mk_fwd(Args args) {
    extern __shared__ __attribute__((aligned(16))) unsigned char lds[];
    const int g_wv = __builtin_amdgcn_readfirstlane(threadIdx.x >> 6);
#define TIDV() ({ int t_ = g_wv * 64 + lane_id(); asm volatile("" : "+v"(t_)); t_; })
    const int G = gridDim.x, bx = blockIdx.x;
    unsigned char* ws = args.ws;
    const float* x = args.in[0]; const int* positions = (const int*)args.in[1];
    const float* g_mix = args.in[2]; const float* w_in = args.in[3]; const float* lb_param = args.in[4]; const float* g_hgrn = args.in[5];
    const float* g_cq = args.in[6]; const float* w_q_up = args.in[7]; const float* g_ckv = args.in[8]; const float* w_kv_up = args.in[9];
    const float* g_qn = args.in[10]; const float* g_kn = args.in[11]; const float* g_mla_out = args.in[12]; const float* w_out = args.in[13];
    const float* g_ffn = args.in[14]; const float* w_up = args.in[15]; const float* w_down = args.in[16];
    float* out = args.out;
    float* RS0 = (float*)(ws + WS_RS0); float* SSQ1 = (float*)(ws + WS_SSQ1); float* SSQP = (float*)(ws + WS_SSQP); float* GQT = (float*)(ws + WS_GQT); float* GKT = (float*)(ws + WS_GKT); float* LBT = (float*)(ws + WS_LBT);
    float* COS = (float*)(ws + WS_COS); float* SIN = (float*)(ws + WS_SIN);
    bf16_t* WIN = (bf16_t*)(ws + WS_WIN); bf16_t* WQ = (bf16_t*)(ws + WS_WQ); bf16_t* WKV = (bf16_t*)(ws + WS_WKV); bf16_t* WOUT = (bf16_t*)(ws + WS_WOUT);
    bf16_t* WUP = (bf16_t*)(ws + WS_WUP); bf16_t* WDN = (bf16_t*)(ws + WS_WDN);
    bf16_t* XB = (bf16_t*)(ws + WS_XB); bf16_t* VB = (bf16_t*)(ws + WS_V); bf16_t* X1B = (bf16_t*)(ws + WS_X1B);
    bf16_t* PROJ = (bf16_t*)(ws + WS_PROJ); bf16_t* HB = (bf16_t*)(ws + WS_HB);
    bf16_t* MIX = (bf16_t*)(ws + WS_MIX); float* SSQA = (float*)(ws + WS_SSQA);
    bf16_t* QB = (bf16_t*)(ws + WS_Q); bf16_t* KB = (bf16_t*)(ws + WS_K);
    const int lo = args.ph_lo, hi = args.ph_hi;
    cooperative_groups::grid_group grid = cooperative_groups::this_grid();
    volatile LAS unsigned* MISC = (volatile LAS unsigned*)((LAS unsigned char*)lds + MISC_OFF);
    { const int tid = TIDV(); if (tid < 32) MISC[tid] = 0u; }
    __syncthreads();
    XcdBarrier bar = xcd_barrier_post((unsigned*)(ws + WS_CTL) + 4096, MISC + 8, TIDV() == 0);
    if (args.ph_hi > 1000) grid.sync();
#define SEAM(k) do { if (lo <= (k) && (k) + 1 < hi) xcd_barrier(bar, TIDV() == 0); } while (0)
#ifndef PHMASK
#define PHMASK 0xFFF
#endif
#define IN(k) (((PHMASK >> (k)) & 1) && lo <= (k) && (k) < hi)
#ifndef REPMASK
#define REPMASK 0
#endif
#define REPS(k) for (int rep_ = 0; rep_ < ((((REPMASK) >> (k)) & 1) ? 2 : 1); ++rep_)

    if (IN(0)) REPS(0) {
        const int tid = TIDV(), lane = tid & 63, wave = g_wv;
        const int vcu = (G % 8 == 0) ? (bx % 8) * (G / 8) + bx / 8 : bx;
        const int gw = vcu * NWAVES + wave, NGW = G * NWAVES;
        LAS float* scr = (LAS float*)((LAS unsigned char*)lds + wave * 16384);
        constexpr int I_IN = 16 * 104, I_Q = 6 * 32, I_KV = 4 * 32, I_OUT = 16 * 32, I_UP = 16 * 128, I_DN = 64 * 32;
        constexpr int NITEMS = I_IN + I_Q + I_KV + I_OUT + I_UP + I_DN;
        const int l31 = lane & 31;
        for (int it = gw; it < NITEMS; it += NGW) {
            int r = it;
            if (r < I_IN) { const int kb = r / 104, nb = r % 104, nd = 32 * nb + l31; const int sc = nd < C_KR ? nd : (nd < DIN ? C_KR + rope_perm(nd - C_KR) : -1);
                tr_item(w_in, DIN, 64 * kb, sc, g_mix, 0, WIN, DM, 64 * kb, 32 * nb, scr, lane); continue; } r -= I_IN;
            if (r < I_Q) { const int kb = r / 32, nb = r % 32, nd = 32 * nb + l31, hh = nd >> 8, c = nd & 255; const int sc = c < 128 ? hh * 192 + c : (c < 192 ? hh * 192 + 128 + rope_perm(c - 128) : -1);
                tr_item(w_q_up, NQ, 64 * kb, sc, g_cq, 0, WQ, QLORA, 64 * kb, 32 * nb, scr, lane); continue; } r -= I_Q;
            if (r < I_KV) { const int kb = r / 32, nb = r % 32; tr_item(w_kv_up, NKV, 64 * kb, 32 * nb + l31, g_ckv, 0, WKV, KVLORA, 64 * kb, 32 * nb, scr, lane); continue; } r -= I_KV;
            if (r < I_OUT) { const int kb = r / 32, nb = r % 32; const int kd0 = 64 * kb, ks0 = kd0 < 512 ? kd0 + 512 : kd0 - 512;
                tr_item(w_out, DM, ks0, 32 * nb + l31, kd0 < 512 ? g_mla_out : nullptr, 512, WOUT, DM, kd0, 32 * nb, scr, lane); continue; } r -= I_OUT;
            if (r < I_UP) { const int kb = r / 128, nb = r % 128; tr_item(w_up, DFF, 64 * kb, 32 * nb + l31, g_ffn, 0, WUP, DM, 64 * kb, 32 * nb, scr, lane); continue; } r -= I_UP;
            { const int kb = r / 32, nb = r % 32; tr_item(w_down, DM, 64 * kb, 32 * nb + l31, nullptr, 0, WDN, DFF, 64 * kb, 32 * nb, scr, lane); }
        }
        for (int i = bx * 512 + tid; i < 512; i += G * 512) ((float*)(ws + WS_GHT))[i] = g_hgrn[i];
        for (int i = bx * 512 + tid; i < 512; i += G * 512) {
            if (i < 256) GQT[i] = i < 128 ? g_qn[i] * QSCALE : (i < 192 ? g_qn[128 + rope_perm(i - 128)] * QSCALE : 0.f);
            else { const int c = i - 256; if (c < 192) GKT[c] = c < 128 ? g_kn[c] : g_kn[128 + rope_perm(c - 128)]; } }
        for (int m = gw; m < M; m += 4 * NGW) rows_to_bf16_rs<4>(x + (size_t)m * DM, XB + (size_t)m * DM, RS0 + m, (size_t)NGW, lane);
        for (int i = bx * 512 + tid; i < 1024; i += G * 512) { const int dir = i >> 9, c = i & 511; const float p0 = lb_param[dir * 1024 + c], p1 = lb_param[dir * 1024 + 512 + c];
            LBT[i] = 1.f / (1.f + expf(p1 - p0)); }
        { const int j = tid & 31; const float invf = powf(10000.0f, -(float)(2 * j) / 64.0f);
          for (int i = bx * 512 + tid; i < M * 32; i += G * 512) { const int row = i >> 5; const float ang = (float)positions[row] * invf; float c, sn; sincos_acc(ang, c, sn); COS[i] = c; SIN[i] = sn; } }
    }
    SEAM(0);
    if (IN(1)) REPS(1) {
        pg8::Gemm g{XB, WIN, M, DINP, DM, DM}; pg8::StaticOrder S; S.init(M, DINP, G, bx);
        LAS float* rsT = (LAS float*)((LAS unsigned char*)lds + TAB_OFF);
        for (int ui = 0; ui < 16; ++ui) { pg8::Unit uu; if (!S.next(ui, uu)) break; const int tid = TIDV(); if (tid < 256) rsT[ui * 256 + tid] = RS0[uu.pm * 256 + tid]; }
        __syncthreads();
        pg8::EpiProj E{PROJ, DINP, rsT, LBT, SSQP, M, (LAS float*)((LAS unsigned char*)lds + EPI_OFF)};
        pg8::gemm_phase<pg8::EpiProj, pg8::StaticOrder, true, true>((LAS unsigned char*)lds, g, S, E, g_wv);
    }
    SEAM(1);
    if (IN(2)) REPS(2) {
        pg8::Gemm g{PROJ + C_CQ, WQ, M, 1024, QLORA, DINP}; pg8::StaticOrder S; S.init(M, 1024, G, bx);
        LAS float* rsT = (LAS float*)((LAS unsigned char*)lds + TAB_OFF);
        for (int ui = 0; ui < 4; ++ui) { pg8::Unit uu; if (!S.next(ui, uu)) break;
            const int tid = TIDV(); if (tid < 256) { const int row = uu.pm * 256 + tid; rsT[ui * 256 + tid] = __builtin_amdgcn_rsqf(((SSQP[row] + SSQP[M + row]) + SSQP[2 * (size_t)M + row]) * (1.f / 384.f) + EPS); } }
        __syncthreads();
        pg8::EpiQ E{QB, rsT, GQT, COS, SIN, (LAS float*)((LAS unsigned char*)lds + EPI_OFF)};
        pg8::gemm_phase<pg8::EpiQ, pg8::StaticOrder, true, true>((LAS unsigned char*)lds, g, S, E, g_wv);
    }
    if (IN(3)) REPS(3) {
        pg8::Gemm g{PROJ + C_CKV, WKV, M, NKV, KVLORA, DINP}; pg8::StaticOrder S; S.init(M, NKV, G, bx);
        LAS float* rsT = (LAS float*)((LAS unsigned char*)lds + TAB_OFF + 8192); LAS float* skT = rsT + 1024;
        for (int ui = 0; ui < 4; ++ui) { pg8::Unit uu; if (!S.next(ui, uu)) break;
            const int tid = TIDV(); if (tid < 256) { const int row = uu.pm * 256 + tid; rsT[ui * 256 + tid] = __builtin_amdgcn_rsqf((SSQP[3 * (size_t)M + row] + SSQP[4 * (size_t)M + row]) * (1.f / 256.f) + EPS); skT[ui * 256 + tid] = SSQP[5 * (size_t)M + row]; } }
        __syncthreads();
        pg8::EpiKV E{KB, VB, PROJ, DINP, C_KR, rsT, skT, GKT, COS, SIN, (LAS float*)((LAS unsigned char*)lds + EPI_OFF)};
        pg8::gemm_phase<pg8::EpiKV, pg8::StaticOrder, true, true>((LAS unsigned char*)lds, g, S, E, g_wv);
    }
    SEAM(4);
    if (IN(5)) {
        if (bx < BATCH * 4) hg::hgrn_bh(bx >> 2, bx & 3, PROJ, MIX, (const float*)(ws + WS_GHT) + (bx & 3) * 128, (char*)lds, g_wv);
        { const int a = bx & 127, bhs = (a >> 6) * 8 + (a & 7), qb = (a >> 3) & 7;
          att::attn_chain(QB, KB, VB, MIX, DM, SSQA, bhs, qb, bx < BATCH * 4 ? 7 : 0, bx < BATCH * 4 ? 8 : 7, SEQ, M, (char*)lds, g_wv); }
    }
    SEAM(7);
    if (IN(8)) REPS(8) {
        pg8::Gemm g{MIX, WOUT, M, DM, DM, DM}; pg8::StaticOrder S; S.init(M, DM, G, bx);
        LAS float* rsbT = (LAS float*)((LAS unsigned char*)lds + EPI_OFF + 4096);
        for (int ui = 0; ui < 4; ++ui) { pg8::Unit uu; if (!S.next(ui, uu)) break;
            const int tid = TIDV(); if (tid < 256) { const int row = uu.pm * 256 + tid; rsbT[ui * 256 + tid] = 1.f / sqrtf(((SSQA[row] + SSQA[M + row]) + (SSQA[2 * (size_t)M + row] + SSQA[3 * (size_t)M + row])) * (1.f / 512.f) + EPS); } }
        __syncthreads();
        pg8::EpiResidX1 E{XB, X1B, SSQ1, DM, M, (LAS float*)((LAS unsigned char*)lds + EPI_OFF), rsbT};
        pg8::gemm_phase<pg8::EpiResidX1, pg8::StaticOrder, true, true>((LAS unsigned char*)lds, g, S, E, g_wv);
    }
    SEAM(8);
    if (IN(10)) REPS(10) {
        pg8::Gemm g{X1B, WUP, M, DFF, DM, DM}; pg8::StaticOrder S; S.init(M, DFF, G, bx);
        LAS float* rsT = (LAS float*)((LAS unsigned char*)lds + TAB_OFF);
        for (int ui = 0; ui < 16; ++ui) { pg8::Unit uu; if (!S.next(ui, uu)) break;
            const int tid = TIDV(); if (tid < 256) { const int row = uu.pm * 256 + tid; rsT[ui * 256 + tid] = __builtin_amdgcn_rsqf(((SSQ1[row] + SSQ1[M + row]) + (SSQ1[2 * (size_t)M + row] + SSQ1[3 * (size_t)M + row])) * (1.f / 1024.f) + EPS); } }
        __syncthreads();
        pg8::EpiUp E{HB, DFF, rsT};
        pg8::gemm_phase<pg8::EpiUp, pg8::StaticOrder, true, true>((LAS unsigned char*)lds, g, S, E, g_wv);
    }
    SEAM(10);
    if (IN(11)) {
        pg8::Gemm g{HB, WDN, M, DM, DFF, DFF}; pg8::StaticOrder S; S.init(M, DM, G, bx);
        pg8::EpiResidBf E{X1B, out, DM};
        pg8::gemm_phase<pg8::EpiResidBf, pg8::StaticOrder, true, true>((LAS unsigned char*)lds, g, S, E, g_wv);
    }
#undef IN
}

extern "C" void kernel_launch(void* const* d_in, const int* in_sizes, int n_in, void* d_out, int out_size, void* d_ws, size_t ws_size, hipStream_t stream) {
    static int ok = 0, grid_blocks = 0;
    if (ok == 0) {
        if (n_in != 17 || in_sizes[0] != M * DM || out_size != M * DM || ws_size < WS_END) {
            fprintf(stderr, "kernel_launch: shape mismatch n_in %d in0 %d out %d ws %zu (need %zu)\n", n_in, n_in > 0 ? in_sizes[0] : -1, out_size, ws_size, (size_t)WS_END); ok = -1; return; }
        if (hipFuncSetAttribute((const void*)mk_fwd, hipFuncAttributeMaxDynamicSharedMemorySize, LDS_BYTES) != hipSuccess) { fprintf(stderr, "kernel_launch: hipFuncSetAttribute failed\n"); ok = -1; return; }
        int dev = 0, cus = 0, per_cu = 0;
        (void)hipGetDevice(&dev); (void)hipDeviceGetAttribute(&cus, hipDeviceAttributeMultiprocessorCount, dev);
        (void)hipOccupancyMaxActiveBlocksPerMultiprocessor(&per_cu, (const void*)mk_fwd, NWAVES * 64, LDS_BYTES);
        if (per_cu < 1 || cus < 1) { fprintf(stderr, "kernel_launch: occupancy query gave %d blocks/CU on %d CUs\n", per_cu, cus); ok = -1; return; }
        grid_blocks = cus * (per_cu > 1 ? 1 : per_cu);
        ok = 1;
    }
    if (ok < 0) return;
    (void)hipMemsetAsync((char*)d_ws + WS_CTL, 0, CTL_ZERO_BYTES, stream);
    Args a{};
    for (int i = 0; i < 17; ++i) a.in[i] = (const float*)d_in[i];
    a.out = (float*)d_out; a.ws = (unsigned char*)d_ws;
    a.ph_lo = 0; a.ph_hi = 12;
    void* kargs[] = {&a};
    (void)hipLaunchCooperativeKernel((const void*)mk_fwd, dim3(grid_blocks), dim3(NWAVES * 64), kargs, LDS_BYTES, stream);
    const hipError_t le = hipPeekAtLastError();
    if (le != hipSuccess) fprintf(stderr, "kernel_launch: launch failed: %s\n", hipGetErrorName(le));
}
```

Before: 2.356 ms.

## Overlap prologue loads, pipeline attention across heads, compact latent buffer, nontemporal stores

The per-row norm tables that each GEMM phase builds are now filled inside the GEMM prologue, after the first tile loads are issued, which removes a separate __syncthreads. The attention chain is restructured so the next head's first tile is computed alongside the previous head's epilogue, and the output write is vectorized with DPP/permute. The MLA latent columns go to a compact 768-wide buffer that the q/kv GEMMs read, and several epilogue stores and HGRN loads become nontemporal. The rope table generation is interleaved with the input bf16 conversion. Together these add scheduling complexity and fragile wait-count assumptions in exchange for less idle time between stages.

```diff
diff --git a/kernel.hip b/kernel.hip
--- a/kernel.hip
+++ b/kernel.hip
@@ -97,7 +97,7 @@
 };
 struct EpiProj {
     static constexpr bool PERM = true, AFTER_DRAIN = false; static constexpr int MIDK = 0;
-    bf16_t* O; int ldc; const PG8_LAS float* rsT; const float* lbt; float* ssqp; int Mrows; PG8_LAS float* red;
+    bf16_t* O; int ldc; const PG8_LAS float* rsT; const float* lbt; float* ssqp; int Mrows; PG8_LAS float* red; bf16_t* lat; int ldl;
     __device__ __forceinline__ void operator()(const Acc& acc, const Unit& u, int wr, int wc, int fr, int fq, int ui) const {
         const int row0 = u.pm * BM + wr * 64 + fr, col0 = u.pn * BM + wc * 32 + 8 * fq;
         const bool gate = (u.pn >= 2 && u.pn < 6), stat = (u.pn >= 10);
@@ -109,7 +109,7 @@
 #pragma unroll
         for (int ai = 0; ai < 2; ++ai)
 #pragma unroll
-            for (int m = 0; m < 4; ++m) { const int row = row0 + ai * HALF + m * 16; const float r = rsT[ui * BM + ai * HALF + wr * 64 + m * 16 + fr]; bf16_t* rowp = O + (size_t)row * ldc + col0; float sq[2];
+            for (int m = 0; m < 4; ++m) { const int row = row0 + ai * HALF + m * 16; const float r = rsT[ui * BM + ai * HALF + wr * 64 + m * 16 + fr]; bf16_t* rowp = stat ? lat + (size_t)row * ldl + (col0 - 10 * BM) : O + (size_t)row * ldc + col0; float sq[2];
 #pragma unroll
                 for (int bj = 0; bj < 2; ++bj) { f32x4 v0 = acc[ai][bj][m][0] * r, v1 = acc[ai][bj][m][1] * r; u32x4 w;
                     sq[bj] = ((v0[0] * v0[0] + v0[1] * v0[1]) + (v0[2] * v0[2] + v0[3] * v0[3])) + ((v1[0] * v1[0] + v1[1] * v1[1]) + (v1[2] * v1[2] + v1[3] * v1[3]));
@@ -120,7 +120,7 @@
                         h16x2 a = {(_Float16)v0[0], (_Float16)v0[1]}, b = {(_Float16)v0[2], (_Float16)v0[3]}, c = {(_Float16)v1[0], (_Float16)v1[1]}, d = {(_Float16)v1[2], (_Float16)v1[3]};
                         w.x = __builtin_bit_cast(unsigned, a); w.y = __builtin_bit_cast(unsigned, b); w.z = __builtin_bit_cast(unsigned, c); w.w = __builtin_bit_cast(unsigned, d);
                     } else { w.x = cvt_pk_bf16(v0[0], v0[1]); w.y = cvt_pk_bf16(v0[2], v0[3]); w.z = cvt_pk_bf16(v1[0], v1[1]); w.w = cvt_pk_bf16(v1[2], v1[3]); }
-                    *(u32x4*)(rowp + bj * HALF) = w; }
+                    if (stat) { asm volatile("" ::: "memory"); *(u32x4*)(rowp + bj * HALF) = w; asm volatile("" ::: "memory"); } else __builtin_nontemporal_store(w, (u32x4*)(rowp + bj * HALF)); }
                 if (stat) { sq[0] += __shfl_xor(sq[0], 16); sq[0] += __shfl_xor(sq[0], 32); sq[1] += __shfl_xor(sq[1], 16); sq[1] += __shfl_xor(sq[1], 32);
                     if (fq == 0) { PG8_LAS float* rp = red + (ai * HALF + wr * 64 + m * 16 + fr) * 8 + wc * 2; rp[0] = sq[0]; rp[1] = sq[1]; } } }
         if (stat) {
@@ -225,7 +225,7 @@
 #pragma unroll
                     for (int e = 0; e < 4; ++e) { const float a = fmaxf(v0[e], 0.f), b = fmaxf(v1[e], 0.f); v0[e] = a * a; v1[e] = b * b; }
                     u32x4 w; w.x = cvt_pk_bf16(v0[0], v0[1]); w.y = cvt_pk_bf16(v0[2], v0[3]); w.z = cvt_pk_bf16(v1[0], v1[1]); w.w = cvt_pk_bf16(v1[2], v1[3]);
-                    *(u32x4*)(rowp + bj * HALF) = w; } }
+                    __builtin_nontemporal_store(w, (u32x4*)(rowp + bj * HALF)); } }
     }
 };
 struct EpiResid {
@@ -314,8 +314,9 @@
         asm volatile("s_waitcnt lgkmcnt(0)" ::: "memory"); __builtin_amdgcn_s_barrier(); asm volatile("" ::: "memory");
     }
 };
-template <class Epi, class Sched, bool ALIGN_EPI = false, bool SP2 = false>
-__device__ __forceinline__ void gemm_phase(PG8_LAS unsigned char* lds, const Gemm g, const Sched& S, const Epi& E, int wv) {
+struct NoPre { __device__ __forceinline__ void operator()() const {} };
+template <class Epi, class Sched, bool ALIGN_EPI = false, bool SP2 = false, class Pre = NoPre>
+__device__ __forceinline__ void gemm_phase(PG8_LAS unsigned char* lds, const Gemm g, const Sched& S, const Epi& E, int wv, const Pre& pre = Pre()) {
     int lane = lane_id(); asm volatile("" : "+v"(lane));
     const int wid = wv, tid = wv * 64 + lane, wr = wid >> 2, wc = wid & 3, fr = lane & 15, fq = lane >> 4;
     const int K = g.K, nt = K / BK, lda = g.lda;
@@ -356,12 +357,14 @@
     S.a_ready(cur);
     if constexpr (SP2) {
         PG8_STAGE(PG8_SB(0, 0), cB, voffB); PG8_STAGE(PG8_SB(0, 1), cB + hstepB, voffB); PG8_STAGE(PG8_SA(0, 0), cA, voffA); PG8_STAGE(PG8_SA(0, 1), cA + hstepA, voffA);
+        pre(); asm volatile("" ::: "memory");
         if (wr == 1) PG8_BAR;
         PG8_WAIT_V(2); PG8_BAR;
         PG8_STAGE(PG8_SB(1, 0), cB + kstep, voffB); PG8_STAGE(PG8_SA(1, 0), cA + kstep, voffA); PG8_STAGE(PG8_SB(1, 1), cB + hstepB + kstep, voffB);
         PG8_WAIT_V(6); PG8_BAR;
     } else {
         PG8_STAGE(PG8_SB(0, 0), cB, voffB); PG8_STAGE(PG8_SA(0, 0), cA, voffA); PG8_STAGE(PG8_SB(0, 1), cB + hstepB, voffB); PG8_STAGE(PG8_SA(0, 1), cA + hstepA, voffA);
+        pre(); asm volatile("" ::: "memory");
         if (wr == 1) PG8_BAR;
         PG8_WAIT_V(4); PG8_BAR;
         PG8_STAGE(PG8_SB(1, 0), cB + kstep, voffB); PG8_STAGE(PG8_SA(1, 0), cA + kstep, voffA); PG8_STAGE(PG8_SB(1, 1), cB + hstepB + kstep, voffB);
@@ -517,7 +520,7 @@
     unsigned b0 = cvt_pk_bf16(P[BASE + 4], P[BASE + 5]), b1 = cvt_pk_bf16(P[BASE + 6], P[BASE + 7]);                              \
     auto r0 = __builtin_amdgcn_permlane32_swap(a0, b0, false, false); auto r1 = __builtin_amdgcn_permlane32_swap(a1, b1, false, false); \
     u32x4 w = {r0[0], r1[0], r0[1], r1[1]}; OUT = __builtin_bit_cast(bf16x8, w); } while (0)
-template <bool FIN>
+template <bool FIN, bool QW = false>
 __device__ __forceinline__ void seg_x(f32x16& n0, f32x16& n1, const LAS char* Ks, const bf16x8* qr, const LAS char* ql, int r32, int hi,
                                       f32x16& f0, f32x16& f1, float alpha, float& l_reg, bf16x8& pa0, bf16x8& pa1, bf16x8& pa2, bf16x8& pa3) {
     n0 = f32x16{}; n1 = f32x16{};
@@ -534,6 +537,7 @@
         n1 = __builtin_amdgcn_mfma_f32_32x32x16_bf16(kb[d0 & 1], qv, n1, 0, 0, 0);
         SBAR();
         if (d0 + 2 < 12) KRD(d0 + 2, d0 & 1);
+        if constexpr (QW) { if (d0 == 7) asm volatile("s_waitcnt vmcnt(8)" ::: "memory"); }
         if (d0 + 1 >= 8 && d0 + 1 < 12) qlv = *reinterpret_cast<const LAS bf16x8*>(ql + (d0 + 1 - 8) * 1024);
         if constexpr (FIN) {
             if (d0 < 4) {
@@ -583,7 +587,6 @@
 constexpr int L_K = 0, L_VV = 3 * SHM_K, L_WS = L_VV + 3 * SHM_V, L_QL = L_WS + NW * 64 * 4, ATT_LDS = L_QL + NW * 4096;
 __device__ __forceinline__ void attn_chain(const bf16_t* __restrict__ QB, const bf16_t* __restrict__ KBp, const bf16_t* __restrict__ VBp, bf16_t* __restrict__ MIXp, int ldo, float* __restrict__ SSQAp,
                                            int bhs, int qb, int k0, int k1, int seq, int Mrows, char* lds, int wv) {
-    int lane0 = lane_id(); asm volatile("" : "+v"(lane0));
     const int wid = wv;
     LAS unsigned char* l3 = (LAS unsigned char*)lds;
     const LAS char* K_lds = (const LAS char*)l3 + L_K;
@@ -606,63 +609,86 @@
     if ((j) + 2 < NT) DMA_K((j) + 2, (((KB) + 2) % 3) * SHM_K); if ((j) + 1 < NT) DMA_V((j) + 1, (((KB) + 1) % 3) * SHM_V); } while (0)
 #define RESC(a) do { if (__any((a) < 1.f)) { if (hi == 0) al_l[r32] = (a); asm volatile("s_waitcnt lgkmcnt(0)" ::: "memory"); \
     _Pragma("unroll") for (int d = 0; d < 4; ++d) _Pragma("unroll") for (int r = 0; r < 16; ++r) o[d][r] *= al_l[crow(r, hi)]; } } while (0)
-#define TILE(j, KB, PN0, PN1, MNN, ALN, PF0, PF1, AF) do { TOP(j, KB); \
+#define TILE_BODY(KB, PN0, PN1, MNN, ALN, PF0, PF1, AF) do { \
     seg_x<true>(PN0, PN1, K_lds + (KB) * SHM_K, qr, ql, r32, hi, PF0, PF1, AF, l_reg, pa0, pa1, pa2, pa3); \
     seg_y(o, vb0 + (((KB) + 2) % 3) * SHM_V, pa0, pa1, pa2, pa3, PN0, PN1, m_reg, MNN, ALN); RESC(ALN); } while (0)
+#define TILE(j, KB, PN0, PN1, MNN, ALN, PF0, PF1, AF) do { TOP(j, KB); TILE_BODY(KB, PN0, PN1, MNN, ALN, PF0, PF1, AF); } while (0)
     const int NT = seq / KVBLK;
-    {
-        int lane = lane0; asm volatile("" : "+v"(lane)); const int r32 = lane & 31, hi = lane >> 5;
-        const size_t bh0 = (size_t)(16 * k0 + bhs);
-        QLOAD(QB + (bh0 * seq + qb * 256) * DQK); DMA_KP(KBp + bh0 * seq * DQK, 0, 0); DMA_VP(VBp + bh0 * seq * DV, 0, 0); DMA_KP(KBp + bh0 * seq * DQK, 1, SHM_K);
-    }
+#define ATT_EPILOGUE(BH_) do { \
+        if (hi == 0) li_l[r32] = l_reg; asm volatile("s_waitcnt lgkmcnt(0)" ::: "memory"); \
+        float rli[16]; \
+        _Pragma("unroll") \
+        for (int r = 0; r < 16; ++r) rli[r] = __builtin_amdgcn_rcpf(li_l[crow(r, hi)]); \
+        const int b = (int)(BH_ >> 2), h = (int)(BH_ & 3); \
+        bf16_t* Ow = MIXp + ((size_t)b * seq + qb * 256 + wid * QBLK) * ldo + h * 128; \
+        float* ssq = SSQAp + (size_t)h * Mrows + (size_t)b * seq + qb * 256; \
+        float myss = 0.f; \
+        const unsigned sel1 = (lane & 1) ? 0x03020706u : 0x05040100u; const bool p1 = (lane & 2) != 0; \
+        bf16_t* Oq = Ow + (long)(4 * hi + (lane & 3)) * ldo + 4 * (r32 >> 2); \
+        _Pragma("unroll") \
+        for (int g = 0; g < 4; ++g) { float sq[4] = {0.f, 0.f, 0.f, 0.f}; \
+        _Pragma("unroll") \
+            for (int d0 = 0; d0 < 4; ++d0) { float a[4]; \
+        _Pragma("unroll") \
+                for (int e = 0; e < 4; ++e) { a[e] = o[d0][4 * g + e] * rli[4 * g + e]; sq[e] += a[e] * a[e]; } \
+                const unsigned wA = cvtpk(a[0], a[1]), wB = cvtpk(a[2], a[3]); \
+                const unsigned tA = (unsigned)__builtin_amdgcn_update_dpp(0, (int)wA, 0xB1, 0xF, 0xF, true), tB = (unsigned)__builtin_amdgcn_update_dpp(0, (int)wB, 0xB1, 0xF, 0xF, true); \
+                const unsigned xA = __builtin_amdgcn_perm(tA, wA, sel1), xB = __builtin_amdgcn_perm(tB, wB, sel1); \
+                const unsigned tt = (unsigned)__builtin_amdgcn_update_dpp(0, (int)(p1 ? xA : xB), 0x4E, 0xF, 0xF, true); \
+                u32x2 w; w.x = p1 ? tt : xA; w.y = p1 ? xB : tt; \
+                *(u32x2*)(Oq + (long)(8 * g) * ldo + d0 * 32) = w; } \
+        _Pragma("unroll") \
+            for (int e = 0; e < 4; ++e) { const int r = 4 * g + e; float q = dpp_sum8(sq[e]); \
+                q += __builtin_bit_cast(float, __builtin_amdgcn_update_dpp(0, __builtin_bit_cast(int, q), 0x128, 0xF, 0xF, true)); \
+                q += __builtin_bit_cast(float, __builtin_amdgcn_ds_swizzle(__builtin_bit_cast(int, q), 0x401F)); \
+                if (r32 == r) myss = q; } } \
+        if (r32 < 16) ssq[wid * QBLK + crow(r32, hi)] = myss; } while (0)
+    { int lane = lane_id(); asm volatile("" : "+v"(lane)); const int r32 = lane & 31, hi = lane >> 5;
+      const size_t bh0 = (size_t)(16 * k0 + bhs); DMA_KP(KBp + bh0 * seq * DQK, 0, 0); QLOAD(QB + (bh0 * seq + qb * 256) * DQK); }
+    float m_reg = -1e30f, l_reg = 0.f, mnA, mnB, alA, alB = 1.f; f32x16 o[4] = {}; f32x16 pA0, pA1, pB0 = {}, pB1; bf16x8 pa0, pa1, pa2, pa3;
+#pragma unroll
+    for (int r = 0; r < 16; ++r) pB1[r] = -1e30f;
     for (int k = k0; k < k1; ++k) {
-        const size_t bh = (size_t)(16 * k + bhs); const bool has_next = (k + 1 < k1);
-        int lane = lane0; asm volatile("" : "+v"(lane)); const int r32 = lane & 31, hi = lane >> 5;
+        const size_t bh = (size_t)(16 * k + bhs), bhn = bh + 16; const bool has_next = (k + 1 < k1);
+        const bf16_t* Kh = KBp + bh * seq * DQK; const bf16_t* Vh = VBp + bh * seq * DV;
+        int lane = lane_id(); asm volatile("" : "+v"(lane)); const int r32 = lane & 31, hi = lane >> 5;
         const LAS char* ql = (const LAS char*)l3 + L_QL + wid * 4096 + lane * 16;
         const int vb0 = (int)(uintptr_t)(lds + L_VV) + v_rd_base(lane);
-        const bf16_t* Kh = KBp + bh * seq * DQK; const bf16_t* Vh = VBp + bh * seq * DV;
-        float m_reg = -1e30f, l_reg = 0; f32x16 o[4] = {};
-        f32x16 pA0, pA1, pB0, pB1; float mnA, mnB, alA, alB; bf16x8 pa0, pa1, pa2, pa3;
-        TOP(0, 0);
-        seg_x<false>(pA0, pA1, K_lds, qr, ql, r32, hi, pA0, pA1, 1.f, l_reg, pa0, pa1, pa2, pa3); partialSM(pA0, pA1, m_reg, mnA, alA);
+        asm volatile("s_waitcnt vmcnt(12) lgkmcnt(0)" ::: "memory"); __builtin_amdgcn_s_barrier(); asm volatile("" ::: "memory");
+        DMA_V(0, 0); DMA_K(1, SHM_K); DMA_K(2, 2 * SHM_K);
+        seg_x<true, true>(pA0, pA1, K_lds, qr, ql, r32, hi, pB0, pB1, alB, l_reg, pa0, pa1, pa2, pa3);
+        float m_new = -1e30f;
+        seg_y(o, vb0 + 1 * SHM_V, pa0, pa1, pa2, pa3, pA0, pA1, m_new, mnA, alA);
+        if (k > k0) ATT_EPILOGUE(bh - 16);
+        m_reg = m_new; l_reg = 0.f;
+#pragma unroll
+        for (int d = 0; d < 4; ++d) o[d] = f32x16{};
         for (int j = 1; j + 6 < NT; j += 6) {
-            TILE(j,     1, pB0, pB1, mnB, alB, pA0, pA1, alA);
+            if (j == 1) { if (k > k0) asm volatile("s_waitcnt vmcnt(16) lgkmcnt(0)" ::: "memory"); else asm volatile("s_waitcnt vmcnt(3) lgkmcnt(0)" ::: "memory");
+                __builtin_amdgcn_s_barrier(); asm volatile("" ::: "memory");
+                DMA_V(1, 1 * SHM_V); DMA_K(3, 0 * SHM_K); DMA_V(2, 2 * SHM_V); }
+            else TOP(j, 1);
+            TILE_BODY(1, pB0, pB1, mnB, alB, pA0, pA1, alA);
             TILE(j + 1, 2, pA0, pA1, mnA, alA, pB0, pB1, alB);
             TILE(j + 2, 0, pB0, pB1, mnB, alB, pA0, pA1, alA);
             TILE(j + 3, 1, pA0, pA1, mnA, alA, pB0, pB1, alB);
             TILE(j + 4, 2, pB0, pB1, mnB, alB, pA0, pA1, alA);
             TILE(j + 5, 0, pA0, pA1, mnA, alA, pB0, pB1, alB);
         }
-        const size_t bhn = bh + 16;
         TOP(NT - 1, 1);
-        if (has_next) DMA_KP(KBp + bhn * seq * DQK, 0, 0);
+        if (has_next) { int lane = lane_id(); asm volatile("" : "+v"(lane)); DMA_KP(KBp + bhn * seq * DQK, 0, 0); }
         seg_x<true>(pB0, pB1, K_lds + 1 * SHM_K, qr, ql, r32, hi, pA0, pA1, alA, l_reg, pa0, pa1, pa2, pa3);
         asm volatile("" ::: "memory");
-        if (has_next) QLOAD(QB + (bhn * seq + qb * 256) * DQK);
+        if (has_next) { int ln_ = lane_id(); asm volatile("" : "+v"(ln_)); const int r32 = ln_ & 31, hi = ln_ >> 5; QLOAD(QB + (bhn * seq + qb * 256) * DQK); }
         seg_y(o, vb0 + 0 * SHM_V, pa0, pa1, pa2, pa3, pB0, pB1, m_reg, mnB, alB); RESC(alB);
-        finishSM(pB0, pB1, alB, l_reg, pa0, pa1, pa2, pa3); SBAR();
-        pv_d0(o, vb0 + 1 * SHM_V, pa0, pa1, pa2, pa3);
-        if (hi == 0) li_l[r32] = l_reg; asm volatile("s_waitcnt lgkmcnt(0)" ::: "memory");
-        float rli[16];
-#pragma unroll
-        for (int r = 0; r < 16; ++r) rli[r] = __builtin_amdgcn_rcpf(li_l[crow(r, hi)]);
-        const int b = (int)(bh >> 2), h = (int)(bh & 3);
-        bf16_t* Ow = MIXp + ((size_t)b * seq + qb * 256 + wid * QBLK) * ldo + h * 128;
-        float* ssq = SSQAp + (size_t)h * Mrows + (size_t)b * seq + qb * 256;
-        float myss = 0.f;
-#pragma unroll
-        for (int r = 0; r < 16; ++r) { const int orow = crow(r, hi); float sq = 0.f;
-#pragma unroll
-            for (int d0 = 0; d0 < 4; ++d0) { const float v = o[d0][r] * rli[r]; sq += v * v; Ow[(long)orow * ldo + d0 * 32 + r32] = (bf16_t)f2bf(v); }
-            sq = dpp_sum8(sq);
-            sq += __builtin_bit_cast(float, __builtin_amdgcn_update_dpp(0, __builtin_bit_cast(int, sq), 0x128, 0xF, 0xF, true));
-            sq += __shfl_xor(sq, 16);
-            if (r32 == r) myss = sq; }
-        if (r32 < 16) ssq[wid * QBLK + crow(r32, hi)] = myss;
-        if (has_next) { asm volatile("s_waitcnt lgkmcnt(0)" ::: "memory"); __builtin_amdgcn_s_barrier(); asm volatile("" ::: "memory");
-            DMA_VP(VBp + bhn * seq * DV, 0, 0); DMA_KP(KBp + bhn * seq * DQK, 1, SHM_K); }
-        else { asm volatile("s_waitcnt vmcnt(0) lgkmcnt(0)" ::: "memory"); __builtin_amdgcn_s_barrier(); asm volatile("" ::: "memory"); }
-    }
+    }
+    int lane = lane_id(); asm volatile("" : "+v"(lane)); const int r32 = lane & 31, hi = lane >> 5;
+    const int vb0 = (int)(uintptr_t)(lds + L_VV) + v_rd_base(lane);
+    finishSM(pB0, pB1, alB, l_reg, pa0, pa1, pa2, pa3); SBAR();
+    pv_d0(o, vb0 + 1 * SHM_V, pa0, pa1, pa2, pa3);
+    ATT_EPILOGUE((size_t)(16 * (k1 - 1) + bhs));
+    asm volatile("s_waitcnt vmcnt(0) lgkmcnt(0)" ::: "memory"); __builtin_amdgcn_s_barrier(); asm volatile("" ::: "memory");
+#undef ATT_EPILOGUE
 #undef DMA_K
 #undef DMA_V
 #undef DMA_KP
@@ -670,6 +696,7 @@
 #undef QLOAD
 #undef TOP
 #undef TILE
+#undef TILE_BODY
 #undef RESC
 }
 }
@@ -692,7 +719,7 @@
     const int cq = C_Q + h * 128 + c4, cf = C_FF + dir * 512 + h * 128 + c4, ci = C_I + h * 128 + c4;
 #pragma unroll
     for (int i = 0; i < 4; ++i) { const int j = j0 + i, pos = dir ? (64 * cs + 63 - j) : (64 * cs + j); const bf16_t* rp = pbase + (size_t)pos * DINP;
-        P.q4[i] = *(const u32x2*)(rp + cq); P.l4[i] = *(const u32x2*)(rp + cf); P.v4[i] = *(const u32x2*)(rp + ci); }
+        P.q4[i] = __builtin_nontemporal_load((const u32x2*)(rp + cq)); P.l4[i] = __builtin_nontemporal_load((const u32x2*)(rp + cf)); P.v4[i] = __builtin_nontemporal_load((const u32x2*)(rp + ci)); }
 }
 __device__ __forceinline__ void stage_c(char* lds, f32x16 (&S)[4], f32x16 (&o)[2]  , _Float16* ofp  , int rstride  , bool second, int eb, int lane_, int part  ) {
     int lane = lane_; asm volatile("" : "+v"(lane));
@@ -701,18 +728,27 @@
     const int vbV = (int)(uintptr_t)(lds + L_V) + v_rd_base(lane) + eb * 512, vbK = (int)(uintptr_t)(lds + L_KE) + v_rd_base(lane);
     if (part == 0) {
 #pragma unroll
-    for (int db = 0; db < 4; ++db)
-#pragma unroll
-        for (int s = 0; s < 2; ++s) {
-            u32x4 sw; sw.x = cvtpk(S[db][8 * s + 0], S[db][8 * s + 1]); sw.y = cvtpk(S[db][8 * s + 2], S[db][8 * s + 3]);
-            sw.z = cvtpk(S[db][8 * s + 4], S[db][8 * s + 5]); sw.w = cvtpk(S[db][8 * s + 6], S[db][8 * s + 7]);
-            const bf16x8 sf = __builtin_bit_cast(bf16x8, sw);
-#pragma unroll
-            for (int jb = 0; jb < 2; ++jb) { const int row = 32 * jb + r32, d0 = 32 * db + 16 * s + 4 * hi;
-                const u32x2 a0 = *(const u32x2*)(lds + L_QE + swzA(row, d0 * 2)), a1 = *(const u32x2*)(lds + L_QE + swzA(row, (d0 + 8) * 2));
-                const u32x4 aw = {a0.x, a0.y, a1.x, a1.y};
-                o[jb] = __builtin_amdgcn_mfma_f32_32x32x16_bf16(__builtin_bit_cast(bf16x8, aw), sf, o[jb], 0, 0, 0); }
-        }
+    for (int dp2 = 0; dp2 < 2; ++dp2) {
+        u32x2 qa[2][2][2][2];
+#pragma unroll
+        for (int dd = 0; dd < 2; ++dd)
+#pragma unroll
+            for (int s = 0; s < 2; ++s)
+#pragma unroll
+                for (int jb = 0; jb < 2; ++jb) { const int row = 32 * jb + r32, d0 = 32 * (2 * dp2 + dd) + 16 * s + 4 * hi;
+                    qa[dd][s][jb][0] = *(const u32x2*)(lds + L_QE + swzA(row, d0 * 2)); qa[dd][s][jb][1] = *(const u32x2*)(lds + L_QE + swzA(row, (d0 + 8) * 2)); }
+#pragma unroll
+        for (int dd = 0; dd < 2; ++dd)
+#pragma unroll
+            for (int s = 0; s < 2; ++s) { const int db = 2 * dp2 + dd;
+                u32x4 sw; sw.x = cvtpk(S[db][8 * s + 0], S[db][8 * s + 1]); sw.y = cvtpk(S[db][8 * s + 2], S[db][8 * s + 3]);
+                sw.z = cvtpk(S[db][8 * s + 4], S[db][8 * s + 5]); sw.w = cvtpk(S[db][8 * s + 6], S[db][8 * s + 7]);
+                const bf16x8 sf = __builtin_bit_cast(bf16x8, sw);
+#pragma unroll
+                for (int jb = 0; jb < 2; ++jb) { const u32x4 aw = {qa[dd][s][jb][0].x, qa[dd][s][jb][0].y, qa[dd][s][jb][1].x, qa[dd][s][jb][1].y};
+                    o[jb] = __builtin_amdgcn_mfma_f32_32x32x16_bf16(__builtin_bit_cast(bf16x8, aw), sf, o[jb], 0, 0, 0); }
+            }
+    }
     return; }
     const float* dv = (const float*)(lds + L_DV) + 4 * hi;
 #define KRAW(DB, P) const s16x4 P##l0 = tr_read<v_rd_off(DB, 0, 0)>(vbK), P##h0 = tr_read<v_rd_off(DB, 0, 1)>(vbK), P##l1 = tr_read<v_rd_off(DB, 1, 0)>(vbK), P##h1 = tr_read<v_rd_off(DB, 1, 1)>(vbK), \
@@ -802,7 +838,7 @@
 #pragma unroll
                     for (int r = 0; r < 16; ++r) o[jb][r] = (float)p0[(32 * jb + 8 * (r >> 2) + (r & 3)) * rstride]; }
             const long grow = row0 + (dir ? -drow : drow); const bf16_t* gp = proj + (size_t)grow * DINP + C_G + h * 128 + 16 * dseg;
-            gq0 = *(const u32x4*)gp; gq1 = *(const u32x4*)(gp + 8);
+            gq0 = __builtin_nontemporal_load((const u32x4*)gp); gq1 = __builtin_nontemporal_load((const u32x4*)(gp + 8));
         } else { o[0] = f32x16{}; o[1] = f32x16{}; }
         const int I = wid >> 1;
         f32x4 rr[5];
@@ -857,21 +893,26 @@
         asm volatile("s_waitcnt lgkmcnt(0)" ::: "memory"); __builtin_amdgcn_s_barrier(); asm volatile("" ::: "memory");
         if (k + 1 < 64) { const int k1 = k + 1, i1 = k1 >> 1, d1 = k1 & 1; load_chunk(pre, pbase, h, d1, d1 ? 31 - i1 : i1, wid, lane); }
         if (mine) stage_c(lds, S, o, rawp, rstride, second, wid & 3, lane, 0);
-        else for (int blk = (wid & 3); blk < 10; blk += 4) {
-            int bi, bjj; if (blk == 0) { bi = 0; bjj = 0; } else if (blk < 3) { bi = 1; bjj = blk - 1; } else if (blk < 6) { bi = 2; bjj = blk - 3; } else { bi = 3; bjj = blk - 6; }
-            const int base = (bi == 0) ? 0 : (bi == 1) ? 16 : (bi == 2) ? 48 : 96;
-            const int xm = ((lane & 15) << 4), cq4 = 16 * (lane >> 4);
-            const char* ap = lds + L_QT + (16 * bi + (lane & 15)) * 256; const char* bp = lds + L_KT + (base + 16 * bjj + (lane & 15)) * 256;
-            bf16x8 av[4], bv[4];
-#pragma unroll
-            for (int ks = 0; ks < 4; ++ks) { const int cb = (64 * ks + cq4) ^ xm; av[ks] = *(const bf16x8*)(ap + cb); bv[ks] = *(const bf16x8*)(bp + cb); }
-            f32x4 acc = {0.f, 0.f, 0.f, 0.f};
-#pragma unroll
-            for (int ks = 0; ks < 4; ++ks) acc = __builtin_amdgcn_mfma_f32_16x16x32_bf16(av[ks], bv[ks], acc, 0, 0, 0);
-            const int sl = lane & 15;
-#pragma unroll
-            for (int r = 0; r < 4; ++r) { const int jl = (lane >> 4) * 4 + r; const float v = (bi != bjj || sl <= jl) ? acc[r] : 0.f;
-                *(bf16_t*)(lds + L_P + swzP(16 * bi + jl, (16 * bjj + sl) * 2)) = (bf16_t)(cvtpk(v, v) & 0xffffu); }
+        else {
+            int lane_b = lane; asm volatile("" : "+v"(lane_b));
+            const int q = wid & 3, xm = ((lane_b & 15) << 4), cq4 = 16 * (lane_b >> 4), sl = lane_b & 15;
+#define BLK_IDX(blk, bi, bjj, base) int bi, bjj; if ((blk) == 0) { bi = 0; bjj = 0; } else if ((blk) < 3) { bi = 1; bjj = (blk) - 1; } else if ((blk) < 6) { bi = 2; bjj = (blk) - 3; } else { bi = 3; bjj = (blk) - 6; } \
+            const int base = (bi == 0) ? 0 : (bi == 1) ? 16 : (bi == 2) ? 48 : 96
+#define BLK_LOAD(bi, bjj, base, av, bv) bf16x8 av[4], bv[4]; { const char* ap = lds + L_QT + (16 * bi + sl) * 256; const char* bp = lds + L_KT + (base + 16 * bjj + sl) * 256; \
+            _Pragma("unroll") for (int ks = 0; ks < 4; ++ks) { const int cb = (64 * ks + cq4) ^ xm; av[ks] = *(const bf16x8*)(ap + cb); bv[ks] = *(const bf16x8*)(bp + cb); } }
+#define BLK_MMA(acc, av, bv) f32x4 acc = {0.f, 0.f, 0.f, 0.f}; _Pragma("unroll") for (int ks = 0; ks < 4; ++ks) acc = __builtin_amdgcn_mfma_f32_16x16x32_bf16(av[ks], bv[ks], acc, 0, 0, 0); __builtin_amdgcn_sched_barrier(0)
+#define BLK_WR(bi, bjj, acc) do { _Pragma("unroll") for (int r = 0; r < 4; ++r) { const int jl = (lane_b >> 4) * 4 + r; const float v = (bi != bjj || sl <= jl) ? acc[r] : 0.f; \
+                *(bf16_t*)(lds + L_P + swzP(16 * bi + jl, (16 * bjj + sl) * 2)) = (bf16_t)(cvtpk(v, v) & 0xffffu); } } while (0)
+            BLK_IDX(q, bi0, bj0, base0); BLK_IDX(q + 4, bi1, bj1, base1);
+            BLK_LOAD(bi0, bj0, base0, av0, bv0); BLK_MMA(acc0, av0, bv0);
+            BLK_LOAD(bi1, bj1, base1, av1, bv1); __builtin_amdgcn_sched_barrier(0);
+            BLK_WR(bi0, bj0, acc0); BLK_MMA(acc1, av1, bv1);
+            if (q < 2) { BLK_IDX(q + 8, bi2, bj2, base2); BLK_LOAD(bi2, bj2, base2, av2, bv2); __builtin_amdgcn_sched_barrier(0); BLK_WR(bi1, bj1, acc1); BLK_MMA(acc2, av2, bv2); BLK_WR(bi2, bj2, acc2); }
+            else BLK_WR(bi1, bj1, acc1);
+#undef BLK_WR
+#undef BLK_IDX
+#undef BLK_LOAD
+#undef BLK_MMA
         }
         asm volatile("s_waitcnt lgkmcnt(0)" ::: "memory"); __builtin_amdgcn_s_barrier(); asm volatile("" ::: "memory");
         if (mine) stage_c(lds, S, o, rawp, rstride, second, wid & 3, lane, 1);
@@ -991,13 +1032,14 @@
         *(u32x4*)(WT + (size_t)(nd0 + n) * Kd + kd0 + 8 * c) = o; }
     asm volatile("s_waitcnt lgkmcnt(0)" ::: "memory");
 }
-template <int R>
-__device__ __forceinline__ void rows_to_bf16_rs(const float* x0, bf16_t* o0, float* rs0, size_t rstep, int lane) {
+template <int R, class F>
+__device__ __forceinline__ void rows_to_bf16_rs(const float* x0, bf16_t* o0, float* rs0, size_t rstep, int lane, const F& between) {
     f32x4 v[R][4]; float s[R];
 #pragma unroll
     for (int r = 0; r < R; ++r) { const f32x4* xr = (const f32x4*)(x0 + (size_t)r * rstep * DM) + lane;
 #pragma unroll
-        for (int j = 0; j < 4; ++j) v[r][j] = xr[64 * j]; }
+        for (int j = 0; j < 4; ++j) v[r][j] = __builtin_nontemporal_load(&xr[64 * j]); }
+    __builtin_amdgcn_sched_barrier(0); between(); __builtin_amdgcn_sched_barrier(0);
 #pragma unroll
     for (int r = 0; r < R; ++r) { float a = 0.f;
 #pragma unroll
@@ -1043,6 +1085,8 @@
     bf16_t* XB = (bf16_t*)(ws + WS_XB); bf16_t* VB = (bf16_t*)(ws + WS_V); bf16_t* X1B = (bf16_t*)(ws + WS_X1B);
     bf16_t* PROJ = (bf16_t*)(ws + WS_PROJ); bf16_t* HB = (bf16_t*)(ws + WS_HB);
     bf16_t* MIX = (bf16_t*)(ws + WS_MIX); float* SSQA = (float*)(ws + WS_SSQA);
+    bf16_t* LAT = (bf16_t*)(ws + WS_MIX);
+    constexpr int LATP = 768;
     bf16_t* QB = (bf16_t*)(ws + WS_Q); bf16_t* KB = (bf16_t*)(ws + WS_K);
     const int lo = args.ph_lo, hi = args.ph_hi;
     cooperative_groups::grid_group grid = cooperative_groups::this_grid();
@@ -1085,24 +1129,31 @@
         for (int i = bx * 512 + tid; i < 512; i += G * 512) {
             if (i < 256) GQT[i] = i < 128 ? g_qn[i] * QSCALE : (i < 192 ? g_qn[128 + rope_perm(i - 128)] * QSCALE : 0.f);
             else { const int c = i - 256; if (c < 192) GKT[c] = c < 128 ? g_kn[c] : g_kn[128 + rope_perm(c - 128)]; } }
-        for (int m = gw; m < M; m += 4 * NGW) rows_to_bf16_rs<4>(x + (size_t)m * DM, XB + (size_t)m * DM, RS0 + m, (size_t)NGW, lane);
+        { const int jf = tid & 31; const float invf = powf(10000.0f, -(float)(2 * jf) / 64.0f);
+          int ti = bx * 512 + tid;
+          const int TS = G * 512;
+          int pn0 = (ti < M * 32) ? positions[ti >> 5] : 0, pn1 = (ti + TS < M * 32) ? positions[(ti + TS) >> 5] : 0;
+          auto tab2 = [&]() {
+              const int pc0 = pn0, pc1 = pn1, i0 = ti, i1 = ti + TS; ti += 2 * TS;
+              pn0 = (ti < M * 32) ? positions[ti >> 5] : 0; pn1 = (ti + TS < M * 32) ? positions[(ti + TS) >> 5] : 0;
+              if (i0 < M * 32) { float c, sn; sincos_acc((float)pc0 * invf, c, sn); COS[i0] = c; SIN[i0] = sn; }
+              if (i1 < M * 32) { float c, sn; sincos_acc((float)pc1 * invf, c, sn); COS[i1] = c; SIN[i1] = sn; } };
+          for (int m = gw; m < M; m += 4 * NGW) rows_to_bf16_rs<4>(x + (size_t)m * DM, XB + (size_t)m * DM, RS0 + m, (size_t)NGW, lane, tab2);
+          for (; ti < M * 32; ti += G * 512) { const int row = ti >> 5; const float ang = (float)positions[row] * invf; float c, sn; sincos_acc(ang, c, sn); COS[ti] = c; SIN[ti] = sn; } }
         for (int i = bx * 512 + tid; i < 1024; i += G * 512) { const int dir = i >> 9, c = i & 511; const float p0 = lb_param[dir * 1024 + c], p1 = lb_param[dir * 1024 + 512 + c];
             LBT[i] = 1.f / (1.f + expf(p1 - p0)); }
-        { const int j = tid & 31; const float invf = powf(10000.0f, -(float)(2 * j) / 64.0f);
-          for (int i = bx * 512 + tid; i < M * 32; i += G * 512) { const int row = i >> 5; const float ang = (float)positions[row] * invf; float c, sn; sincos_acc(ang, c, sn); COS[i] = c; SIN[i] = sn; } }
     }
     SEAM(0);
     if (IN(1)) REPS(1) {
         pg8::Gemm g{XB, WIN, M, DINP, DM, DM}; pg8::StaticOrder S; S.init(M, DINP, G, bx);
         LAS float* rsT = (LAS float*)((LAS unsigned char*)lds + TAB_OFF);
-        for (int ui = 0; ui < 16; ++ui) { pg8::Unit uu; if (!S.next(ui, uu)) break; const int tid = TIDV(); if (tid < 256) rsT[ui * 256 + tid] = RS0[uu.pm * 256 + tid]; }
-        __syncthreads();
-        pg8::EpiProj E{PROJ, DINP, rsT, LBT, SSQP, M, (LAS float*)((LAS unsigned char*)lds + EPI_OFF)};
-        pg8::gemm_phase<pg8::EpiProj, pg8::StaticOrder, true, true>((LAS unsigned char*)lds, g, S, E, g_wv);
+        auto pre = [&]() { for (int ui = 0; ui < 16; ++ui) { pg8::Unit uu; if (!S.next(ui, uu)) break; const int tid = TIDV(); if (tid < 256) rsT[ui * 256 + tid] = RS0[uu.pm * 256 + tid]; } };
+        pg8::EpiProj E{PROJ, DINP, rsT, LBT, SSQP, M, (LAS float*)((LAS unsigned char*)lds + EPI_OFF), LAT, LATP};
+        pg8::gemm_phase<pg8::EpiProj, pg8::StaticOrder, true, true>((LAS unsigned char*)lds, g, S, E, g_wv, pre);
     }
     SEAM(1);
     if (IN(2)) REPS(2) {
-        pg8::Gemm g{PROJ + C_CQ, WQ, M, 1024, QLORA, DINP}; pg8::StaticOrder S; S.init(M, 1024, G, bx);
+        pg8::Gemm g{LAT, WQ, M, 1024, QLORA, LATP}; pg8::StaticOrder S; S.init(M, 1024, G, bx);
         LAS float* rsT = (LAS float*)((LAS unsigned char*)lds + TAB_OFF);
         for (int ui = 0; ui < 4; ++ui) { pg8::Unit uu; if (!S.next(ui, uu)) break;
             const int tid = TIDV(); if (tid < 256) { const int row = uu.pm * 256 + tid; rsT[ui * 256 + tid] = __builtin_amdgcn_rsqf(((SSQP[row] + SSQP[M + row]) + SSQP[2 * (size_t)M + row]) * (1.f / 384.f) + EPS); } }
@@ -1111,13 +1162,12 @@
         pg8::gemm_phase<pg8::EpiQ, pg8::StaticOrder, true, true>((LAS unsigned char*)lds, g, S, E, g_wv);
     }
     if (IN(3)) REPS(3) {
-        pg8::Gemm g{PROJ + C_CKV, WKV, M, NKV, KVLORA, DINP}; pg8::StaticOrder S; S.init(M, NKV, G, bx);
+        pg8::Gemm g{LAT + (C_CKV - C_CQ), WKV, M, NKV, KVLORA, LATP}; pg8::StaticOrder S; S.init(M, NKV, G, bx);
         LAS float* rsT = (LAS float*)((LAS unsigned char*)lds + TAB_OFF + 8192); LAS float* skT = rsT + 1024;
-        for (int ui = 0; ui < 4; ++ui) { pg8::Unit uu; if (!S.next(ui, uu)) break;
-            const int tid = TIDV(); if (tid < 256) { const int row = uu.pm * 256 + tid; rsT[ui * 256 + tid] = __builtin_amdgcn_rsqf((SSQP[3 * (size_t)M + row] + SSQP[4 * (size_t)M + row]) * (1.f / 256.f) + EPS); skT[ui * 256 + tid] = SSQP[5 * (size_t)M + row]; } }
-        __syncthreads();
-        pg8::EpiKV E{KB, VB, PROJ, DINP, C_KR, rsT, skT, GKT, COS, SIN, (LAS float*)((LAS unsigned char*)lds + EPI_OFF)};
-        pg8::gemm_phase<pg8::EpiKV, pg8::StaticOrder, true, true>((LAS unsigned char*)lds, g, S, E, g_wv);
+        auto pre = [&]() { for (int ui = 0; ui < 4; ++ui) { pg8::Unit uu; if (!S.next(ui, uu)) break;
+            const int tid = TIDV(); if (tid < 256) { const int row = uu.pm * 256 + tid; rsT[ui * 256 + tid] = __builtin_amdgcn_rsqf((SSQP[3 * (size_t)M + row] + SSQP[4 * (size_t)M + row]) * (1.f / 256.f) + EPS); skT[ui * 256 + tid] = SSQP[5 * (size_t)M + row]; } } };
+        pg8::EpiKV E{KB, VB, LAT, LATP, C_KR - C_CQ, rsT, skT, GKT, COS, SIN, (LAS float*)((LAS unsigned char*)lds + EPI_OFF)};
+        pg8::gemm_phase<pg8::EpiKV, pg8::StaticOrder, true, true>((LAS unsigned char*)lds, g, S, E, g_wv, pre);
     }
     SEAM(4);
     if (IN(5)) {
@@ -1129,21 +1179,19 @@
     if (IN(8)) REPS(8) {
         pg8::Gemm g{MIX, WOUT, M, DM, DM, DM}; pg8::StaticOrder S; S.init(M, DM, G, bx);
         LAS float* rsbT = (LAS float*)((LAS unsigned char*)lds + EPI_OFF + 4096);
-        for (int ui = 0; ui < 4; ++ui) { pg8::Unit uu; if (!S.next(ui, uu)) break;
-            const int tid = TIDV(); if (tid < 256) { const int row = uu.pm * 256 + tid; rsbT[ui * 256 + tid] = 1.f / sqrtf(((SSQA[row] + SSQA[M + row]) + (SSQA[2 * (size_t)M + row] + SSQA[3 * (size_t)M + row])) * (1.f / 512.f) + EPS); } }
-        __syncthreads();
+        auto pre = [&]() { for (int ui = 0; ui < 4; ++ui) { pg8::Unit uu; if (!S.next(ui, uu)) break;
+            const int tid = TIDV(); if (tid < 256) { const int row = uu.pm * 256 + tid; rsbT[ui * 256 + tid] = 1.f / sqrtf(((SSQA[row] + SSQA[M + row]) + (SSQA[2 * (size_t)M + row] + SSQA[3 * (size_t)M + row])) * (1.f / 512.f) + EPS); } } };
         pg8::EpiResidX1 E{XB, X1B, SSQ1, DM, M, (LAS float*)((LAS unsigned char*)lds + EPI_OFF), rsbT};
-        pg8::gemm_phase<pg8::EpiResidX1, pg8::StaticOrder, true, true>((LAS unsigned char*)lds, g, S, E, g_wv);
+        pg8::gemm_phase<pg8::EpiResidX1, pg8::StaticOrder, true, true>((LAS unsigned char*)lds, g, S, E, g_wv, pre);
     }
     SEAM(8);
     if (IN(10)) REPS(10) {
         pg8::Gemm g{X1B, WUP, M, DFF, DM, DM}; pg8::StaticOrder S; S.init(M, DFF, G, bx);
         LAS float* rsT = (LAS float*)((LAS unsigned char*)lds + TAB_OFF);
-        for (int ui = 0; ui < 16; ++ui) { pg8::Unit uu; if (!S.next(ui, uu)) break;
-            const int tid = TIDV(); if (tid < 256) { const int row = uu.pm * 256 + tid; rsT[ui * 256 + tid] = __builtin_amdgcn_rsqf(((SSQ1[row] + SSQ1[M + row]) + (SSQ1[2 * (size_t)M + row] + SSQ1[3 * (size_t)M + row])) * (1.f / 1024.f) + EPS); } }
-        __syncthreads();
+        auto pre = [&]() { for (int ui = 0; ui < 16; ++ui) { pg8::Unit uu; if (!S.next(ui, uu)) break;
+            const int tid = TIDV(); if (tid < 256) { const int row = uu.pm * 256 + tid; rsT[ui * 256 + tid] = __builtin_amdgcn_rsqf(((SSQ1[row] + SSQ1[M + row]) + (SSQ1[2 * (size_t)M + row] + SSQ1[3 * (size_t)M + row])) * (1.f / 1024.f) + EPS); } } };
         pg8::EpiUp E{HB, DFF, rsT};
-        pg8::gemm_phase<pg8::EpiUp, pg8::StaticOrder, true, true>((LAS unsigned char*)lds, g, S, E, g_wv);
+        pg8::gemm_phase<pg8::EpiUp, pg8::StaticOrder, true, true>((LAS unsigned char*)lds, g, S, E, g_wv, pre);
     }
     SEAM(10);
     if (IN(11)) {
```

New measurement: 2.302 ms, median of 3. -2.3%, faster.
